# Optimization experiments

Hardware: AMD Instinct MI355X
Metric: run time of the kernel (lower is better)

Reference implementation:

```python
"""Hybrid interleaved decoder trunk: 4 post-norm (DeepNorm) residual layers.

Layer i uses token mixer (i mod 2):
  0 -> gated DeltaNet (short causal conv on q/k/v, per-head decay, chunked delta rule)
  1 -> differential attention (two causal softmax maps per head, learned lambda, rotary)
Every token mixer is followed by a gated ConvFFN (causal depthwise conv, width 3).
x <- LayerNorm(alpha * x + sublayer(x)), alpha = (2*DEPTH)^(1/4).

Inputs:  x (BATCH, SEQ, D_MODEL) float32, positions (BATCH, SEQ) int32, per-layer weights.
Output:  (BATCH, SEQ, D_MODEL).
"""
import math
import jax, jax.numpy as jnp
from jax import lax

D_MODEL = 1024
BATCH = 32
SEQ = 2048
DEPTH = 4

N_MIXERS = 2
N_GDN_LAYERS = (DEPTH + 1) // 2
N_DIFF_LAYERS = DEPTH // 2

GDN_HEADS = 8
GDN_DK = 128
GDN_DV = 128
GDN_QK = GDN_HEADS * GDN_DK
GDN_V = GDN_HEADS * GDN_DV
GDN_CONV = 4
GDN_CHUNK = 64
GDN_IN = 2 * GDN_QK + 2 * GDN_V + 2 * GDN_HEADS

DIFF_HEADS = 8
DIFF_HD = D_MODEL // (2 * DIFF_HEADS)
DIFF_IN = 3 * D_MODEL
DIFF_Q_BLOCK = 128
ROPE_THETA = 10000.0

FFN_HIDDEN = 2816
FFN_CONV = 3

DEEPNORM_ALPHA = (2.0 * DEPTH) ** 0.25
DEEPNORM_BETA = (8.0 * DEPTH) ** -0.25
LN_EPS = 1e-5
RMS_EPS = 1e-6


def layer_norm(x, g, b):
    xf = x.astype(jnp.float32)
    mu = jnp.mean(xf, -1, keepdims=True)
    var = jnp.mean(jnp.square(xf - mu), -1, keepdims=True)
    return ((xf - mu) * lax.rsqrt(var + LN_EPS)).astype(x.dtype) * g + b


def rms_norm(x, w):
    xf = x.astype(jnp.float32)
    return (xf * lax.rsqrt(jnp.mean(xf * xf, -1, keepdims=True) + RMS_EPS)).astype(x.dtype) * w


def l2_norm(x):
    xf = x.astype(jnp.float32)
    return xf * lax.rsqrt(jnp.sum(xf * xf, -1, keepdims=True) + RMS_EPS)


def causal_dwconv(x, w):
    """Causal depthwise conv over positions. x [B,T,C], w [K,C]; y_t = sum_j w[j] x_{t-K+1+j}."""
    K = w.shape[0]
    T = x.shape[1]
    xp = jnp.pad(x, ((0, 0), (K - 1, 0), (0, 0)))
    y = xp[:, K - 1:K - 1 + T] * w[K - 1]
    for j in range(K - 1):
        y = y + xp[:, j:j + T] * w[j]
    return y


def rope_tables(positions, head_dim):
    inv_freq = ROPE_THETA ** (-jnp.arange(0, head_dim, 2, dtype=jnp.float32) / head_dim)
    ang = positions.astype(jnp.float32)[..., None] * inv_freq
    return jnp.cos(ang)[:, :, None, None, :], jnp.sin(ang)[:, :, None, None, :]


def apply_rope(x, cos, sin):
    """Rotate-half rotary on the last axis. x [B,T,H,2,hd], cos/sin [B,T,1,1,hd/2]."""
    xf = x.astype(jnp.float32)
    x1, x2 = jnp.split(xf, 2, -1)
    return jnp.concatenate([x1 * cos - x2 * sin, x2 * cos + x1 * sin], -1).astype(x.dtype)


def gated_delta_rule_chunked(q, k, v, g, beta):
    """S_t = exp(g_t) (I - b_t k_t k_t^T) S_{t-1} + b_t k_t v_t^T,  o_t = S_t^T q_t / sqrt(dk).
    q,k [B,T,H,dk] (unit norm), v [B,T,H,dv], g [B,T,H] (log decay <= 0), beta [B,T,H]."""
    f32 = jnp.float32
    B, T, H, dk = q.shape
    dv = v.shape[-1]
    C = GDN_CHUNK
    N = T // C

    def to_chunks(t):
        t = t.astype(f32).reshape((B, N, C, H) + t.shape[3:])
        return jnp.moveaxis(t, (1, 3), (0, 2))

    q = to_chunks(q) * (dk ** -0.5)
    k = to_chunks(k)
    v = to_chunks(v)
    beta = to_chunks(beta)
    gc = jnp.cumsum(to_chunks(g), axis=-1)
    causal = jnp.tril(jnp.ones((C, C), bool))
    strict = jnp.tril(jnp.ones((C, C), bool), -1)
    decay = jnp.exp(jnp.where(causal, gc[..., :, None] - gc[..., None, :], -jnp.inf))

    kb = k * beta[..., None]
    low = jnp.where(strict, jnp.einsum('nbhid,nbhjd->nbhij', kb, k) * decay, 0.0)
    a_mat = low + jnp.eye(C, dtype=f32)
    rhs = jnp.concatenate([v * beta[..., None], kb * jnp.exp(gc)[..., None]], -1)
    sol = lax.linalg.triangular_solve(a_mat, rhs, left_side=True, lower=True, unit_diagonal=True)
    u, w = sol[..., :dv], sol[..., dv:]

    attn_intra = jnp.where(causal, jnp.einsum('nbhid,nbhjd->nbhij', q, k) * decay, 0.0)
    q_dec = q * jnp.exp(gc)[..., None]
    g_last = gc[..., -1]
    k_dec = k * jnp.exp(g_last[..., None] - gc)[..., None]

    def step(S, xs):
        q_i, k_i, u_i, w_i, a_i, gl = xs
        v_new = u_i - jnp.einsum('bhcd,bhde->bhce', w_i, S)
        o = jnp.einsum('bhcd,bhde->bhce', q_i, S) + jnp.einsum('bhij,bhje->bhie', a_i, v_new)
        S = S * jnp.exp(gl)[..., None, None] + jnp.einsum('bhcd,bhce->bhde', k_i, v_new)
        return S, o

    S0 = jnp.zeros((B, H, dk, dv), f32)
    _, o = lax.scan(step, S0, (q_dec, k_dec, u, w, attn_intra, g_last))
    return jnp.moveaxis(o, (0, 2), (1, 3)).reshape(B, T, H, dv)


def gated_deltanet(x, w_in, conv_w, a_log, dt_bias, norm_w, w_out):
    B, T, _ = x.shape
    h = x @ w_in
    s0 = 2 * GDN_QK + GDN_V
    qkv, gate, a, b = jnp.split(h, [s0, s0 + GDN_V, s0 + GDN_V + GDN_HEADS], axis=-1)
    qkv = jax.nn.silu(causal_dwconv(qkv, conv_w))
    q, k, v = jnp.split(qkv, [GDN_QK, 2 * GDN_QK], axis=-1)
    q = l2_norm(q.reshape(B, T, GDN_HEADS, GDN_DK))
    k = l2_norm(k.reshape(B, T, GDN_HEADS, GDN_DK))
    v = v.reshape(B, T, GDN_HEADS, GDN_DV)
    beta = jax.nn.sigmoid(b.astype(jnp.float32))
    g = -jnp.exp(a_log.astype(jnp.float32)) * jax.nn.softplus(a.astype(jnp.float32) + dt_bias.astype(jnp.float32))
    o = gated_delta_rule_chunked(q, k, v, g, beta).astype(x.dtype)
    o = rms_norm(o, norm_w) * jax.nn.silu(gate.reshape(B, T, GDN_HEADS, GDN_DV))
    return o.reshape(B, T, GDN_V) @ w_out


def diff_attention(x, cos, sin, w_in, lam_q1, lam_k1, lam_q2, lam_k2, subln_w, w_out, lambda_init):
    B, T, _ = x.shape
    q, k, v = jnp.split(x @ w_in, 3, axis=-1)
    q = apply_rope(q.reshape(B, T, DIFF_HEADS, 2, DIFF_HD), cos, sin)
    k = apply_rope(k.reshape(B, T, DIFF_HEADS, 2, DIFF_HD), cos, sin)
    v = v.reshape(B, T, DIFF_HEADS, 2 * DIFF_HD)
    f32 = jnp.float32
    lam = (jnp.exp(jnp.sum(lam_q1.astype(f32) * lam_k1.astype(f32)))
           - jnp.exp(jnp.sum(lam_q2.astype(f32) * lam_k2.astype(f32))) + lambda_init)
    nb = T // DIFF_Q_BLOCK
    q_blocks = jnp.moveaxis(q.reshape(B, nb, DIFF_Q_BLOCK, DIFF_HEADS, 2, DIFF_HD), 1, 0)
    kpos = jnp.arange(T)
    scale = DIFF_HD ** -0.5

    def block(args):
        q_blk, i = args
        s = jnp.einsum('bqhcd,bkhcd->bhcqk', q_blk, k, preferred_element_type=f32) * scale
        qpos = i * DIFF_Q_BLOCK + jnp.arange(DIFF_Q_BLOCK)
        s = jnp.where(kpos[None, :] <= qpos[:, None], s, -jnp.inf)
        p = jax.nn.softmax(s, axis=-1)
        p = p[:, :, 0] - lam * p[:, :, 1]
        return jnp.einsum('bhqk,bkhe->bqhe', p.astype(v.dtype), v)

    o = lax.map(block, (q_blocks, jnp.arange(nb)))
    o = jnp.moveaxis(o, 0, 1).reshape(B, T, DIFF_HEADS, 2 * DIFF_HD)
    o = rms_norm(o, subln_w) * (1.0 - lambda_init)
    return o.reshape(B, T, D_MODEL) @ w_out


def conv_ffn(x, w_up, conv_w, conv_b, w_down):
    h = causal_dwconv(x @ w_up, conv_w) + conv_b
    a, b = jnp.split(h, 2, axis=-1)
    return (jax.nn.silu(a) * b) @ w_down


def setup_inputs(seed: int = 0) -> dict:
    key = jax.random.key(seed)
    ks = jax.random.split(key, 24)
    f32 = jnp.float32
    nrm = lambda k, shape, s: jax.random.normal(k, shape, f32) * s
    x = jax.random.normal(ks[0], (BATCH, SEQ, D_MODEL), f32)
    offset = jax.random.randint(ks[1], (BATCH, 1), 0, 4096, dtype=jnp.int32)
    positions = offset + jnp.arange(SEQ, dtype=jnp.int32)[None, :]
    ng, nd = N_GDN_LAYERS, N_DIFF_LAYERS
    conv_ch = 2 * GDN_QK + GDN_V
    dt = jnp.exp(jax.random.uniform(ks[2], (ng, GDN_HEADS), f32, math.log(1e-3), math.log(1e-1)))
    return {
        "x": x,
        "positions": positions,
        "gdn_w_in": nrm(ks[3], (ng, D_MODEL, GDN_IN), D_MODEL ** -0.5),
        "gdn_conv_w": nrm(ks[4], (ng, GDN_CONV, conv_ch), GDN_CONV ** -0.5),
        "gdn_a_log": jnp.log(jax.random.uniform(ks[5], (ng, GDN_HEADS), f32, 1.0, 16.0)),
        "gdn_dt_bias": dt + jnp.log(-jnp.expm1(-dt)),
        "gdn_norm_w": 1.0 + nrm(ks[6], (ng, GDN_DV), 0.02),
        "gdn_w_out": nrm(ks[7], (ng, GDN_V, D_MODEL), GDN_V ** -0.5 * DEEPNORM_BETA),
        "diff_w_in": nrm(ks[8], (nd, D_MODEL, DIFF_IN), D_MODEL ** -0.5),
        "diff_lam_q1": nrm(ks[9], (nd, DIFF_HD), 0.1),
        "diff_lam_k1": nrm(ks[10], (nd, DIFF_HD), 0.1),
        "diff_lam_q2": nrm(ks[11], (nd, DIFF_HD), 0.1),
        "diff_lam_k2": nrm(ks[12], (nd, DIFF_HD), 0.1),
        "diff_subln_w": 1.0 + nrm(ks[13], (nd, 2 * DIFF_HD), 0.02),
        "diff_w_out": nrm(ks[14], (nd, D_MODEL, D_MODEL), D_MODEL ** -0.5 * DEEPNORM_BETA),
        "ffn_w_up": nrm(ks[15], (DEPTH, D_MODEL, 2 * FFN_HIDDEN), D_MODEL ** -0.5),
        "ffn_conv_w": nrm(ks[16], (DEPTH, FFN_CONV, 2 * FFN_HIDDEN), FFN_CONV ** -0.5),
        "ffn_conv_b": nrm(ks[17], (DEPTH, 2 * FFN_HIDDEN), 0.01),
        "ffn_w_down": nrm(ks[18], (DEPTH, FFN_HIDDEN, D_MODEL), FFN_HIDDEN ** -0.5 * DEEPNORM_BETA),
        "ln_mix_g": 1.0 + nrm(ks[19], (DEPTH, D_MODEL), 0.02),
        "ln_mix_b": nrm(ks[20], (DEPTH, D_MODEL), 0.01),
        "ln_ffn_g": 1.0 + nrm(ks[21], (DEPTH, D_MODEL), 0.02),
        "ln_ffn_b": nrm(ks[22], (DEPTH, D_MODEL), 0.01),
    }


def reference(x, positions, gdn_w_in, gdn_conv_w, gdn_a_log, gdn_dt_bias, gdn_norm_w, gdn_w_out,
              diff_w_in, diff_lam_q1, diff_lam_k1, diff_lam_q2, diff_lam_k2, diff_subln_w, diff_w_out,
              ffn_w_up, ffn_conv_w, ffn_conv_b, ffn_w_down, ln_mix_g, ln_mix_b, ln_ffn_g, ln_ffn_b):
    cos, sin = rope_tables(positions, DIFF_HD)
    for i in range(DEPTH):
        j = i // N_MIXERS
        if i % N_MIXERS == 0:
            m = gated_deltanet(x, gdn_w_in[j], gdn_conv_w[j], gdn_a_log[j], gdn_dt_bias[j],
                               gdn_norm_w[j], gdn_w_out[j])
        else:
            lambda_init = 0.8 - 0.6 * math.exp(-0.3 * i)
            m = diff_attention(x, cos, sin, diff_w_in[j], diff_lam_q1[j], diff_lam_k1[j],
                               diff_lam_q2[j], diff_lam_k2[j], diff_subln_w[j], diff_w_out[j],
                               lambda_init)
        x = layer_norm(DEEPNORM_ALPHA * x + m, ln_mix_g[i], ln_mix_b[i])
        f = conv_ffn(x, ffn_w_up[i], ffn_conv_w[i], ffn_conv_b[i], ffn_w_down[i])
        x = layer_norm(DEEPNORM_ALPHA * x + f, ln_ffn_g[i], ln_ffn_b[i])
    return x
```

## Files before the change

kernel.hip:

```cpp
#include <hip/hip_runtime.h>
#include <hip/hip_cooperative_groups.h>
#include <cstdio>
#include <cstdint>
namespace cg = cooperative_groups;
#ifndef PROBE_REP
#define PROBE_REP 0
#endif
#define REPS(k) for (int rep_ = 0; rep_ < ((PROBE_REP) == (k) ? 2 : 1); ++rep_)
namespace pg8 {
#define PG8_LAS __attribute__((address_space(3)))
typedef unsigned short bf16_t;
typedef short bf16x8 __attribute__((ext_vector_type(8)));
typedef float f32x4 __attribute__((ext_vector_type(4)));
typedef unsigned u32x4 __attribute__((ext_vector_type(4)));
constexpr int BM = 256, BK = 64, HALF = 128, HTB = HALF * BK * 2  , STAGE_BYTES = 8 * HTB, NXCD = 8, WGM = 8;

__host__ __device__ __forceinline__ int lds_byte(int r, int c) { const int st = (r >> 4) * 2 + (c >> 5), rr = r & 15, cc = c & 31, ob = rr * 64 + cc * 2; return st * 1024 + (ob ^ (((ob >> 9) & 1) << 5)); }
__host__ __device__ __forceinline__ void stage_rc(int b, int& R, int& C) { const int st = b / 1024, sb = b % 1024, swz = sb ^ (((sb >> 9) & 1) << 5); R = (st >> 1) * 16 + swz / 64; C = (st & 1) * 32 + (swz % 64) / 2; }
__host__ __device__ __forceinline__ int perm32(int rho) { const int n = rho >> 4, i = rho & 15; return 8 * (i >> 2) + 4 * n + (i & 3); }

struct Unit { int pm, pn; };
struct Gemm { const bf16_t* A; const bf16_t* Bt; int M, N, K, lda; };

struct StaticOrder {
    int nM, nN, nwg, G, c;
    __host__ __device__ void init(int M, int N, int G_, int c_) { nM = M / BM; nN = N / BM; nwg = nM * nN; G = G_; c = c_; }
    __host__ __device__ bool next(int i, Unit& u) const {
        const long L = (long)i * G + c; if (L >= nwg) return false;
        int wgid = (int)L; { const int q = nwg / NXCD, r = nwg % NXCD, xcd = wgid % NXCD, off = wgid / NXCD; wgid = (xcd < r ? xcd * (q + 1) : r * (q + 1) + (xcd - r) * q) + off; }
        const int nig = WGM * nN, gid = wgid / nig, fm = gid * WGM, gsz = (nM - fm) < WGM ? (nM - fm) : WGM;
        u.pm = fm + ((wgid % nig) % gsz); u.pn = (wgid % nig) / gsz; return true;
    }
    __device__ __forceinline__ void a_ready(const Unit&) const {}
    __device__ __forceinline__ void done(const Unit&) const {}
};
typedef float f32x2 __attribute__((ext_vector_type(2)));
typedef __bf16 bf16x2v __attribute__((ext_vector_type(2)));
__device__ __forceinline__ unsigned cvt_pk_bf16(float lo, float hi) { f32x2 v = {lo, hi}; bf16x2v b = __builtin_convertvector(v, bf16x2v); return __builtin_bit_cast(unsigned, b); }

struct EpiBf16 {
    static constexpr bool PERM = true, AFTER_DRAIN = false;
    bf16_t* O; int ldc;
    __device__ __forceinline__ void operator()(const f32x4 (&acc)[2][2][4][2], const Unit& u, int wr, int wc, int fr, int fq) const {
        const int row0 = u.pm * BM + wr * 64 + fr; const int col0 = u.pn * BM + wc * 32 + 8 * fq;
#pragma unroll
        for (int ai = 0; ai < 2; ++ai)
#pragma unroll
            for (int m = 0; m < 4; ++m) { bf16_t* rowp = O + (size_t)(row0 + ai * HALF + m * 16) * ldc + col0;
#pragma unroll
                for (int bj = 0; bj < 2; ++bj) { const f32x4 v0 = acc[ai][bj][m][0], v1 = acc[ai][bj][m][1];
                    u32x4 w; w.x = cvt_pk_bf16(v0[0], v0[1]); w.y = cvt_pk_bf16(v0[2], v0[3]); w.z = cvt_pk_bf16(v1[0], v1[1]); w.w = cvt_pk_bf16(v1[2], v1[3]);
                    *(u32x4*)(rowp + bj * HALF) = w; } }
    }
};
struct EpiResid {
    static constexpr bool PERM = false, AFTER_DRAIN = false;
    const float* base; float* out; int ldc; float alpha;
    __device__ __forceinline__ void operator()(const f32x4 (&acc)[2][2][4][2], const Unit& u, int wr, int wc, int fr, int fq) const {
        const int col0 = u.pn * BM + wc * 32 + 4 * fq;
#pragma unroll
        for (int ai = 0; ai < 2; ++ai)
#pragma unroll
            for (int m = 0; m < 4; ++m) { const int r = ai * HALF + wr * 64 + m * 16 + fr; const size_t off = (size_t)(u.pm * BM + r) * ldc + col0;
#pragma unroll
                for (int bj = 0; bj < 2; ++bj)
#pragma unroll
                    for (int n = 0; n < 2; ++n) { const f32x4 bs = *(const f32x4*)(base + off + bj * HALF + n * 16); const f32x4 o = bs * alpha + acc[ai][bj][m][n];
                        *(f32x4*)(out + off + bj * HALF + n * 16) = o; }
                asm volatile("" ::: "memory"); }
    }
};

__device__ __forceinline__ float dpp_ror1(float v) { float r; asm volatile("s_nop 1\n\tv_mov_b32_dpp %0, %1 row_ror:1 row_mask:0xf bank_mask:0xf" : "=&v"(r) : "v"(v)); return r; }
__device__ __forceinline__ float dpp_ror2(float v) { float r; asm volatile("s_nop 1\n\tv_mov_b32_dpp %0, %1 row_ror:2 row_mask:0xf bank_mask:0xf" : "=&v"(r) : "v"(v)); return r; }
__device__ __forceinline__ float silu_f(float x) { return x / (1.f + __expf(-x)); }
struct EpiFfnAct {
    static constexpr bool PERM = true, AFTER_DRAIN = false;
    bf16_t* ACT; const float* cw; const float* cb; float* HALO; float* HALO2; PG8_LAS float* hl;
    __device__ __forceinline__ void operator()(const f32x4 (&acc)[2][2][4][2], const Unit& u, int wr, int wc, int fr, int fq) const {
        const int cc0 = wc * 32 + 8 * fq, colA = u.pn * 128 + cc0;
        if (fr >= 14) {
#pragma unroll
            for (int ai = 0; ai < 2; ++ai) { PG8_LAS float* hp = hl + ((2 * ai + wr) * 2 + (fr - 14)) * 256 + cc0;
#pragma unroll
                for (int bj = 0; bj < 2; ++bj)
#pragma unroll
                    for (int n = 0; n < 2; ++n) *(PG8_LAS f32x4*)(hp + bj * 128 + 4 * n) = acc[ai][bj][3][n]; }
            if (wr == 1) { float* gp = HALO + ((size_t)u.pm * 2 + (fr - 14)) * 5632 + colA;
#pragma unroll
                for (int bj = 0; bj < 2; ++bj)
#pragma unroll
                    for (int n = 0; n < 2; ++n) *(f32x4*)(gp + bj * 2816 + 4 * n) = acc[1][bj][3][n]; }
        }
        if (fr < 2 && wr == 0) { float* gp = HALO2 + ((size_t)u.pm * 2 + fr) * 5632 + colA;
#pragma unroll
            for (int bj = 0; bj < 2; ++bj)
#pragma unroll
                for (int n = 0; n < 2; ++n) *(f32x4*)(gp + bj * 2816 + 4 * n) = acc[0][bj][0][n]; }
        asm volatile("s_waitcnt lgkmcnt(0)" ::: "memory"); __builtin_amdgcn_s_barrier(); asm volatile("" ::: "memory");
#pragma unroll
        for (int n = 0; n < 2; ++n) {
            f32x4 wa[3], wb[3];
#pragma unroll
            for (int j = 0; j < 3; ++j) { wa[j] = *(const f32x4*)(cw + j * 5632 + colA + 4 * n); wb[j] = *(const f32x4*)(cw + j * 5632 + 2816 + colA + 4 * n); }
            const f32x4 ba = *(const f32x4*)(cb + colA + 4 * n), bb = *(const f32x4*)(cb + 2816 + colA + 4 * n);
#pragma unroll
            for (int ai = 0; ai < 2; ++ai) {
                const int strip = 2 * ai + wr;
                f32x4 h1a = {0.f, 0.f, 0.f, 0.f}, h2a = h1a, h1b = h1a, h2b = h1a;
                if (strip > 0) { const PG8_LAS float* hp = hl + ((strip - 1) * 2) * 256 + cc0 + 4 * n;
                    h2a = *(const PG8_LAS f32x4*)hp; h1a = *(const PG8_LAS f32x4*)(hp + 256); h2b = *(const PG8_LAS f32x4*)(hp + 128); h1b = *(const PG8_LAS f32x4*)(hp + 256 + 128); }
#pragma unroll
                for (int m = 0; m < 4; ++m) {
                    const f32x4 ca = acc[ai][0][m][n], cbv = acc[ai][1][m][n];
                    float o[4];
#pragma unroll
                    for (int e = 0; e < 4; ++e) {
                        float x1a, x2a, x1b, x2b;
                        if (m > 0) { x1a = dpp_ror1(acc[ai][0][m > 0 ? m - 1 : 0][n][e]); x2a = dpp_ror2(acc[ai][0][m > 0 ? m - 1 : 0][n][e]); x1b = dpp_ror1(acc[ai][1][m > 0 ? m - 1 : 0][n][e]); x2b = dpp_ror2(acc[ai][1][m > 0 ? m - 1 : 0][n][e]); }
                        else { x1a = h1a[e]; x2a = (fr == 0) ? h2a[e] : h1a[e]; x1b = h1b[e]; x2b = (fr == 0) ? h2b[e] : h1b[e]; }
                        const float r1a = dpp_ror1(ca[e]), r2a = dpp_ror2(ca[e]), r1b = dpp_ror1(cbv[e]), r2b = dpp_ror2(cbv[e]);
                        const float p1a = (fr == 0) ? x1a : r1a, p2a = (fr < 2) ? x2a : r2a;
                        const float p1b = (fr == 0) ? x1b : r1b, p2b = (fr < 2) ? x2b : r2b;
                        const float ya = wa[0][e] * p2a + wa[1][e] * p1a + wa[2][e] * ca[e] + ba[e];
                        const float yb = wb[0][e] * p2b + wb[1][e] * p1b + wb[2][e] * cbv[e] + bb[e];
                        o[e] = silu_f(ya) * yb;
                    }
                    typedef unsigned u32x2 __attribute__((ext_vector_type(2)));
                    u32x2 w; w.x = cvt_pk_bf16(o[0], o[1]); w.y = cvt_pk_bf16(o[2], o[3]);
                    *(u32x2*)(ACT + (size_t)(u.pm * BM + ai * HALF + wr * 64 + m * 16 + fr) * 2816 + colA + 4 * n) = w;
                }
            }
        }
    }
};

template <class Epi, class Sched, bool ALIGN_EPI, bool SP2, int KC, int LDAC>
__device__ __forceinline__ void gemm_phase(PG8_LAS unsigned char* lds, const Gemm g, const Sched& S, const Epi& E) {
    int tid_ = threadIdx.x; asm volatile("" : "+v"(tid_));
    const int tid = tid_, wid = __builtin_amdgcn_readfirstlane(tid >> 6), lane = tid & 63, wr = wid >> 2, wc = wid & 3, fr = lane & 15, fq = lane >> 4;
    constexpr int K = KC, nt = K / BK;
    unsigned voffA[2], voffB[2];
#pragma unroll
    for (int i = 0; i < 2; ++i) { int R, C; stage_rc(tid * 16 + i * 8192, R, C); const int Rb = Epi::PERM ? ((R & ~31) + perm32(R & 31)) : R;
        voffA[i] = (unsigned)(R * LDAC + C) * 2u; voffB[i] = (unsigned)(Rb * K + C) * 2u; }
    const size_t kstep = (size_t)(BK * 2);
    const size_t hstepA = (size_t)HALF * LDAC * 2, hstepB = (size_t)HALF * K * 2;
    const size_t tstepA = 2 * hstepA, tstepB = 2 * hstepB;
    const unsigned ldsw = (unsigned)wid * 1024u;
    const int aoff = lds_byte(wr * 64 + fr, fq * 8), boff = lds_byte(wc * 32 + fr, fq * 8);
#define PG8_SA(b, h) (((b) * 2 + (h)) * HTB)
#define PG8_SB(b, h) ((4 + (b) * 2 + (h)) * HTB)
#define PG8_STAGE(bufoff, gbase, voff) do { _Pragma("unroll") for (int _i = 0; _i < 2; ++_i) \
        __builtin_amdgcn_global_load_lds((const unsigned*)((const char*)(gbase) + (voff)[_i]), (PG8_LAS unsigned*)(lds + (bufoff) + ldsw + _i * 8192), 16, 0, 0); } while (0)
#define PG8_LDA(dst, b, h) do { _Pragma("unroll") for (int m = 0; m < 4; ++m) _Pragma("unroll") for (int k = 0; k < 2; ++k) dst[m][k] = *(const PG8_LAS bf16x8*)(lds + PG8_SA(b, h) + aoff + m * 2048 + k * 1024); } while (0)
#define PG8_LDB(dst, b, h) do { _Pragma("unroll") for (int n = 0; n < 2; ++n) _Pragma("unroll") for (int k = 0; k < 2; ++k) dst[n][k] = *(const PG8_LAS bf16x8*)(lds + PG8_SB(b, h) + boff + n * 2048 + k * 1024); } while (0)
#define PG8_MMA(ai, bj, At, Bt) do { __builtin_amdgcn_s_setprio(1); _Pragma("unroll") for (int m = 0; m < 4; ++m) _Pragma("unroll") for (int n = 0; n < 2; ++n) _Pragma("unroll") for (int k = 0; k < 2; ++k) \
        acc[ai][bj][m][n] = __builtin_amdgcn_mfma_f32_16x16x32_bf16(Bt[n][k], At[m][k], acc[ai][bj][m][n], 0, 0, 0); __builtin_amdgcn_s_setprio(0); } while (0)
#define PG8_WAIT_V(n) asm volatile("s_waitcnt vmcnt(" #n ")" ::: "memory")
#define PG8_WAIT_L(n) asm volatile("s_waitcnt lgkmcnt(" #n ")" ::: "memory")
#define PG8_BAR __builtin_amdgcn_s_barrier()
#define PG8_SCHED __builtin_amdgcn_sched_barrier(0)
    Unit cur, nxt; int ui = 0;
    if (!S.next(0, cur)) return;
    f32x4 acc[2][2][4][2];
#pragma unroll
    for (int a = 0; a < 2; ++a)
#pragma unroll
        for (int b = 0; b < 2; ++b)
#pragma unroll
            for (int m = 0; m < 4; ++m)
#pragma unroll
                for (int n = 0; n < 2; ++n) acc[a][b][m][n] = (f32x4){0.f, 0.f, 0.f, 0.f};
    bf16x8 At[4][2], B0[2][2], B1[2][2];
    const char* cA = (const char*)g.A + (size_t)cur.pm * tstepA; const char* cB = (const char*)g.Bt + (size_t)cur.pn * tstepB;
    S.a_ready(cur);
    if constexpr (SP2) {
        PG8_STAGE(PG8_SB(0, 0), cB, voffB); PG8_STAGE(PG8_SB(0, 1), cB + hstepB, voffB); PG8_STAGE(PG8_SA(0, 0), cA, voffA); PG8_STAGE(PG8_SA(0, 1), cA + hstepA, voffA);
        if (wr == 1) PG8_BAR;
        PG8_WAIT_V(2); PG8_BAR;
        PG8_STAGE(PG8_SB(1, 0), cB + kstep, voffB); PG8_STAGE(PG8_SA(1, 0), cA + kstep, voffA); PG8_STAGE(PG8_SB(1, 1), cB + hstepB + kstep, voffB);
        PG8_WAIT_V(6); PG8_BAR;
    } else {
        PG8_STAGE(PG8_SB(0, 0), cB, voffB); PG8_STAGE(PG8_SA(0, 0), cA, voffA); PG8_STAGE(PG8_SB(0, 1), cB + hstepB, voffB); PG8_STAGE(PG8_SA(0, 1), cA + hstepA, voffA);
        if (wr == 1) PG8_BAR;
        PG8_WAIT_V(4); PG8_BAR;
        PG8_STAGE(PG8_SB(1, 0), cB + kstep, voffB); PG8_STAGE(PG8_SA(1, 0), cA + kstep, voffA); PG8_STAGE(PG8_SB(1, 1), cB + hstepB + kstep, voffB);
        PG8_WAIT_V(6); PG8_BAR;
    }
    for (;;) {
        const bool has_next = S.next(ui + 1, nxt);
        const char* nA = has_next ? (const char*)g.A + (size_t)nxt.pm * tstepA : cA; const char* nB = has_next ? (const char*)g.Bt + (size_t)nxt.pn * tstepB : cB;
        for (int t = 0; t < nt; t += 2) {
            const bool last = (t == nt - 2);
            const char* a1 = cA + (size_t)(t + 1) * kstep;
            const char* a2 = last ? nA : cA + (size_t)(t + 2) * kstep; const char* b2 = last ? nB : cB + (size_t)(t + 2) * kstep;
            const char* a3 = a2 + kstep; const char* b3 = b2 + kstep;
            if (last && has_next) S.a_ready(nxt);
            if constexpr (SP2) {
            PG8_LDB(B0, 0, 0); PG8_LDB(B1, 0, 1); PG8_SCHED; PG8_LDA(At, 0, 0); PG8_STAGE(PG8_SA(1, 1), a1 + hstepA, voffA);
            PG8_WAIT_V(8); PG8_WAIT_L(0); PG8_BAR; PG8_MMA(0, 0, At, B0); PG8_MMA(0, 1, At, B1); PG8_BAR; PG8_SCHED;
            PG8_LDA(At, 0, 1); PG8_STAGE(PG8_SB(0, 0), b2, voffB); PG8_STAGE(PG8_SB(0, 1), b2 + hstepB, voffB); PG8_STAGE(PG8_SA(0, 0), a2, voffA);
            PG8_WAIT_V(8); PG8_WAIT_L(0); PG8_BAR; PG8_MMA(1, 0, At, B0); PG8_MMA(1, 1, At, B1); PG8_BAR; PG8_SCHED;
            PG8_LDB(B0, 1, 0); PG8_LDB(B1, 1, 1); PG8_SCHED; PG8_LDA(At, 1, 0); PG8_STAGE(PG8_SA(0, 1), a2 + hstepA, voffA);
            PG8_WAIT_V(8); PG8_WAIT_L(0); PG8_BAR; PG8_MMA(0, 0, At, B0); PG8_MMA(0, 1, At, B1); PG8_BAR; PG8_SCHED;
            PG8_LDA(At, 1, 1); PG8_STAGE(PG8_SB(1, 0), b3, voffB); PG8_STAGE(PG8_SB(1, 1), b3 + hstepB, voffB); PG8_STAGE(PG8_SA(1, 0), a3, voffA);
            PG8_WAIT_V(8); PG8_WAIT_L(0); PG8_BAR; PG8_MMA(1, 0, At, B0); PG8_MMA(1, 1, At, B1); PG8_BAR; PG8_SCHED;
            } else {
            PG8_LDB(B0, 0, 0); PG8_SCHED; PG8_LDA(At, 0, 0); PG8_STAGE(PG8_SA(1, 1), a1 + hstepA, voffA);
            PG8_WAIT_L(8); PG8_BAR; PG8_WAIT_L(0); PG8_MMA(0, 0, At, B0); PG8_BAR; PG8_SCHED;
            PG8_LDB(B1, 0, 1); PG8_STAGE(PG8_SB(0, 0), b2, voffB);
            PG8_BAR; PG8_WAIT_L(0); PG8_MMA(0, 1, At, B1); PG8_BAR;
            PG8_LDA(At, 0, 1); PG8_STAGE(PG8_SA(0, 0), a2, voffA);
            PG8_BAR; PG8_WAIT_L(0); PG8_MMA(1, 0, At, B0); PG8_BAR; PG8_SCHED;
            PG8_STAGE(PG8_SB(0, 1), b2 + hstepB, voffB);
            PG8_WAIT_V(6); PG8_BAR; PG8_MMA(1, 1, At, B1); PG8_BAR;
            PG8_LDB(B0, 1, 0); PG8_SCHED; PG8_LDA(At, 1, 0); PG8_STAGE(PG8_SA(0, 1), a2 + hstepA, voffA);
            PG8_WAIT_L(8); PG8_BAR; PG8_WAIT_L(0); PG8_MMA(0, 0, At, B0); PG8_BAR; PG8_SCHED;
            PG8_LDB(B1, 1, 1); PG8_STAGE(PG8_SB(1, 0), b3, voffB);
            PG8_BAR; PG8_WAIT_L(0); PG8_MMA(0, 1, At, B1); PG8_BAR;
            PG8_LDA(At, 1, 1); PG8_STAGE(PG8_SA(1, 0), a3, voffA);
            PG8_BAR; PG8_WAIT_L(0); PG8_MMA(1, 0, At, B0); PG8_BAR; PG8_SCHED;
            PG8_STAGE(PG8_SB(1, 1), b3 + hstepB, voffB);
            PG8_WAIT_V(6); PG8_BAR; PG8_MMA(1, 1, At, B1); PG8_BAR;
            }
        }
        if constexpr (ALIGN_EPI) { if (wr == 0) PG8_BAR; }
        if constexpr (!Epi::AFTER_DRAIN) { E(acc, cur, wr, wc, fr, fq); S.done(cur); }
        if (!has_next) break;
#pragma unroll
        for (int a = 0; a < 2; ++a)
#pragma unroll
            for (int b = 0; b < 2; ++b)
#pragma unroll
                for (int m = 0; m < 4; ++m)
#pragma unroll
                    for (int n = 0; n < 2; ++n) acc[a][b][m][n] = (f32x4){0.f, 0.f, 0.f, 0.f};
        cur = nxt; cA = nA; cB = nB; ++ui;
        if constexpr (ALIGN_EPI) { if (wr == 1) PG8_BAR; }
    }
    PG8_WAIT_V(0);
    if constexpr (!ALIGN_EPI) { if (wr == 0) PG8_BAR; }
    PG8_BAR;
    if constexpr (Epi::AFTER_DRAIN) { E.fused(acc, cur, wr, wc, fr, fq, lds, wid, lane); S.done(cur); }
#undef PG8_SA
#undef PG8_SB
#undef PG8_STAGE
#undef PG8_LDA
#undef PG8_LDB
#undef PG8_MMA
#undef PG8_WAIT_V
#undef PG8_WAIT_L
#undef PG8_BAR
#undef PG8_SCHED
}
}

#ifdef NO_GEMMB
#define PH_GEMMB if (0)
#else
#define PH_GEMMB
#endif
#ifdef NO_GEMMR
#define PH_GEMMR if (0)
#else
#define PH_GEMMR
#endif
namespace mk {
#define LAS __attribute__((address_space(3)))
typedef unsigned short bf16_t;
typedef short bf16x8 __attribute__((ext_vector_type(8)));
typedef short s16x4 __attribute__((ext_vector_type(4)));
typedef float f32x4 __attribute__((ext_vector_type(4)));
typedef float f32x16 __attribute__((ext_vector_type(16)));
typedef unsigned u32x4 __attribute__((ext_vector_type(4)));
typedef unsigned u32x2 __attribute__((ext_vector_type(2)));
using pg8::cvt_pk_bf16;

constexpr int NB = 32, T = 2048, D = 1024, M = NB * T, DEPTH = 4;
constexpr int NWAVES = 8, NTHR = 512;
constexpr int GDN_N = 4112, GDN_NMAIN = 4096, DIFF_N = 3072, FFN_H = 2816, FFN_N = 5632;
constexpr float LN_EPS = 1e-5f, RMS_EPS = 1e-6f;
constexpr float ALPHA = 1.6817928305074290f;
constexpr float LOG2E = 1.4426950408889634f;
constexpr int MH = M / 2;

constexpr size_t MiB = 1u << 20;
constexpr size_t WS_W = 2 * MiB;
constexpr size_t W_GWIN = 0, W_GWAB = W_GWIN + 2ull * 4096 * 1024 * 2, W_GWOUT = W_GWAB + 2ull * 16 * 1024 * 2, W_DWIN = W_GWOUT + 2ull * 1024 * 1024 * 2,
                 W_DWOUT = W_DWIN + 2ull * 3072 * 1024 * 2, W_FUP = W_DWOUT + 2ull * 1024 * 1024 * 2, W_FDOWN = W_FUP + 4ull * 5632 * 1024 * 2, W_END = W_FDOWN + 4ull * 1024 * 2816 * 2;
static_assert(WS_W + W_END <= 106 * MiB, "weights region");
constexpr size_t WS_GB = 106 * MiB;
constexpr size_t WS_XN = 112 * MiB;
constexpr size_t WS_H = 240 * MiB;
constexpr size_t WS_ACT = WS_H;
constexpr size_t WS_HALO = WS_H + 352 * MiB;
constexpr size_t WS_HALO2 = WS_HALO + 12 * MiB;
constexpr size_t WS_UT = WS_H + 512 * MiB;
constexpr size_t WS_WN = WS_UT + 128 * MiB;
constexpr size_t WS_VT = WS_H + 384 * MiB;
constexpr size_t WS_O = WS_VT + 128 * MiB;
constexpr size_t WS_END = WS_WN + 128 * MiB;
static_assert(WS_END <= 1024 * MiB, "workspace map");
constexpr int LDS_BYTES = 131072 + 2048 + 8192;

__device__ __forceinline__ float bf2f(unsigned short h) { return __uint_as_float((unsigned)h << 16); }
__device__ __forceinline__ unsigned short f2bf(float f) { return (unsigned short)(cvt_pk_bf16(f, 0.f) & 0xffffu); }
__device__ __forceinline__ float wave_sum(float v) {
#pragma unroll
    for (int o = 1; o < 64; o <<= 1) v += __shfl_xor(v, o);
    return v;
}
__device__ __forceinline__ float silu(float x) { return x / (1.f + __expf(-x)); }
__device__ __forceinline__ void unpack8(const u32x4 v, float (&o)[8]) {
    o[0] = __uint_as_float(v.x << 16); o[1] = __uint_as_float(v.x & 0xffff0000u); o[2] = __uint_as_float(v.y << 16); o[3] = __uint_as_float(v.y & 0xffff0000u);
    o[4] = __uint_as_float(v.z << 16); o[5] = __uint_as_float(v.z & 0xffff0000u); o[6] = __uint_as_float(v.w << 16); o[7] = __uint_as_float(v.w & 0xffff0000u);
}
__device__ __forceinline__ u32x4 pack8(const float (&o)[8]) { u32x4 w; w.x = cvt_pk_bf16(o[0], o[1]); w.y = cvt_pk_bf16(o[2], o[3]); w.z = cvt_pk_bf16(o[4], o[5]); w.w = cvt_pk_bf16(o[6], o[7]); return w; }
__device__ __forceinline__ int crow(int r, int hi) { return (r & 3) + 8 * (r >> 2) + 4 * hi; }
#define LDS_WAIT() asm volatile("s_waitcnt lgkmcnt(0)" ::: "memory")
#define MK_IDS() int tid_ = threadIdx.x; asm volatile("" : "+v"(tid_));   \
    const int tid = tid_, lane = tid & 63, wid = __builtin_amdgcn_readfirstlane(tid >> 6); const int G_ = gridDim.x, gw = blockIdx.x * NWAVES + wid, NGW = G_ * NWAVES, gt = blockIdx.x * NTHR + tid, NGT = G_ * NTHR; \
    (void)lane; (void)wid; (void)gw; (void)NGW; (void)gt; (void)NGT

template <bool UPPERM = false> __device__ __forceinline__ void transpose_item(const float* W, int ldw, int K, int nblk, bf16_t* WT, LAS float* scr, int item, int lane) {
    const int kb = item / nblk, nb = item % nblk, k0 = 64 * kb, n0 = 32 * nb;
    const int r0 = UPPERM ? (n0 < FFN_H ? 256 * (n0 >> 7) + (n0 & 127) : 256 * ((n0 - FFN_H) >> 7) + 128 + ((n0 - FFN_H) & 127)) : n0;
#pragma unroll 8
    for (int i = 0; i < 32; ++i) { const int kk = 2 * i + (lane >> 5); scr[kk * 33 + (lane & 31)] = W[(size_t)(k0 + kk) * ldw + n0 + (lane & 31)]; }
    LDS_WAIT();
    const int c = lane & 7;
#pragma unroll
    for (int j = 0; j < 4; ++j) { const int n = (lane >> 3) + 8 * j; const LAS float* s = scr + (8 * c) * 33 + n;
        u32x4 o; o.x = cvt_pk_bf16(s[0 * 33], s[1 * 33]); o.y = cvt_pk_bf16(s[2 * 33], s[3 * 33]); o.z = cvt_pk_bf16(s[4 * 33], s[5 * 33]); o.w = cvt_pk_bf16(s[6 * 33], s[7 * 33]);
        *(u32x4*)(WT + (size_t)(r0 + n) * K + k0 + 8 * c) = o; }
    LDS_WAIT();
}

#define XB_TMO      128
#define XB_XCNT(j)  (256  + 64 * (j))
#define XB_XSUB(j)  (1280 + 64 * (j))
#define XB_XGEN(j)  (2304 + 64 * (j))
#define XB_TOP      3328
#define XB_TOPGEN   3392
#define XCD_BAR_WORDS 3456
#define XB_SPIN_CAP (1u << 18)

__device__ __forceinline__ unsigned xb_ld(unsigned* p)              { return __hip_atomic_load(p, __ATOMIC_RELAXED, __HIP_MEMORY_SCOPE_AGENT); }
__device__ __forceinline__ unsigned xb_add(unsigned* p, unsigned v) { return __hip_atomic_fetch_add(p, v, __ATOMIC_RELAXED, __HIP_MEMORY_SCOPE_AGENT); }
__device__ __forceinline__ unsigned xb_xcc_id() { return (unsigned)__builtin_amdgcn_s_getreg((3 << 11) | 20) & 0xFu; }
#define XB_SPIN(cond, bar) do { unsigned _sp = 0; while (cond) { __builtin_amdgcn_s_sleep(1); \
    if ((++_sp & 255u) == 0u) { if (xb_ld(&(bar)[XB_TMO])) break; if (_sp > XB_SPIN_CAP) { atomicAdd(&(bar)[XB_TMO], 1u); break; } } } } while (0)

struct XcdBarrier {
    unsigned* bar; unsigned x;
    volatile LAS unsigned* st;
};

__device__ __forceinline__ XcdBarrier xcd_barrier_post(unsigned* bar, volatile LAS unsigned* st) {
    XcdBarrier b; b.bar = bar; b.x = xb_xcc_id(); b.st = st;
    if (threadIdx.x == 0) (void)xb_add(&bar[XB_XCNT(b.x)], 1u);
    return b;
}
__device__ __forceinline__ void xcd_barrier_complete(unsigned* bar, unsigned x, unsigned& nloc, unsigned& nx) {
    const unsigned G = gridDim.x * gridDim.y * gridDim.z;
    unsigned sum, cnt, mine, sp = 0u;
    for (;;) {
        sum = 0u; cnt = 0u; mine = 0u;
#pragma unroll
        for (unsigned j = 0; j < 16; ++j) { const unsigned c = xb_ld(&bar[XB_XCNT(j)]); sum += c; cnt += (c > 0u) ? 1u : 0u; mine = (j == x) ? c : mine; }
        if (sum == G) break;
        __builtin_amdgcn_s_sleep(1);
        if ((++sp & 255u) == 0u) { if (xb_ld(&bar[XB_TMO])) break; if (sp > XB_SPIN_CAP) { atomicAdd(&bar[XB_TMO], 1u); break; } }
    }
    nloc = mine > 0u ? mine : 1u; nx = cnt > 0u ? cnt : 1u;
}

__device__ __forceinline__ void xcd_barrier(const XcdBarrier& b) {
    asm volatile("s_waitcnt vmcnt(0)" ::: "memory");
    __syncthreads();
    if (threadIdx.x == 0) {
        unsigned* bar = b.bar;
        __builtin_amdgcn_s_waitcnt(0);
        unsigned nloc = b.st[0], nx = b.st[1];
        if (nloc == 0u) { xcd_barrier_complete(bar, b.x, nloc, nx); b.st[0] = nloc; b.st[1] = nx; }
        const unsigned old = xb_add(&bar[XB_XSUB(b.x)], 1u);
        const unsigned gen = old / nloc;
        if (old + 1u == (gen + 1u) * nloc) {
            __builtin_amdgcn_fence(__ATOMIC_RELEASE, "agent");
            asm volatile("s_waitcnt vmcnt(0)" ::: "memory");
            const unsigned og = xb_add(&bar[XB_TOP], 1u);
            const unsigned tg = og / nx;
            if (og + 1u == (tg + 1u) * nx) xb_add(&bar[XB_TOPGEN], 1u);
            else XB_SPIN(xb_ld(&bar[XB_TOPGEN]) == tg, bar);
            __builtin_amdgcn_fence(__ATOMIC_ACQUIRE, "agent");
            xb_add(&bar[XB_XGEN(b.x)], 1u);
            asm volatile("s_waitcnt vmcnt(0)" ::: "memory");
        } else {
            XB_SPIN(xb_ld(&bar[XB_XGEN(b.x)]) == gen, bar);
            __builtin_amdgcn_fence(__ATOMIC_ACQUIRE, "agent");
            asm volatile("s_waitcnt vmcnt(0)" ::: "memory");
        }
    }
    __syncthreads();
}

struct Params {
    const float* in[23];
    const int* positions;
    float* out;
    unsigned char* ws;
};

__device__ __forceinline__ void prologue(const Params& p, LAS unsigned char* lds) {
    MK_IDS(); const int wave = wid;
    LAS float* scr = (LAS float*)(lds + wave * 16384);
    unsigned char* wsw = p.ws + WS_W;
    constexpr int I_GWIN = 16 * 128, I_SQ = 16 * 32, I_DWIN = 16 * 96, I_FUP = 16 * 176, I_FDN = 44 * 32;
    constexpr int NITEMS = 2 * I_GWIN + 2 * I_SQ + 2 * I_DWIN + 2 * I_SQ + 4 * I_FUP + 4 * I_FDN;
    for (int it = gw; it < NITEMS; it += NGW) {
        int r = it;
        if (r < 2 * I_GWIN) { const int j = r / I_GWIN; r %= I_GWIN; transpose_item(p.in[2] + (size_t)j * 1024 * GDN_N, GDN_N, 1024, 128, (bf16_t*)(wsw + W_GWIN) + (size_t)j * 4096 * 1024, scr, r, lane); continue; } r -= 2 * I_GWIN;
        if (r < 2 * I_SQ) { const int j = r / I_SQ; r %= I_SQ; transpose_item(p.in[7] + (size_t)j * 1024 * 1024, 1024, 1024, 32, (bf16_t*)(wsw + W_GWOUT) + (size_t)j * 1024 * 1024, scr, r, lane); continue; } r -= 2 * I_SQ;
        if (r < 2 * I_DWIN) { const int j = r / I_DWIN; r %= I_DWIN; transpose_item(p.in[8] + (size_t)j * 1024 * DIFF_N, DIFF_N, 1024, 96, (bf16_t*)(wsw + W_DWIN) + (size_t)j * 3072 * 1024, scr, r, lane); continue; } r -= 2 * I_DWIN;
        if (r < 2 * I_SQ) { const int j = r / I_SQ; r %= I_SQ; transpose_item(p.in[14] + (size_t)j * 1024 * 1024, 1024, 1024, 32, (bf16_t*)(wsw + W_DWOUT) + (size_t)j * 1024 * 1024, scr, r, lane); continue; } r -= 2 * I_SQ;
        if (r < 4 * I_FUP) { const int j = r / I_FUP; r %= I_FUP; transpose_item<true>(p.in[15] + (size_t)j * 1024 * FFN_N, FFN_N, 1024, 176, (bf16_t*)(wsw + W_FUP) + (size_t)j * 5632 * 1024, scr, r, lane); continue; } r -= 4 * I_FUP;
        { const int j = r / I_FDN; r %= I_FDN; transpose_item(p.in[18] + (size_t)j * 2816 * 1024, 1024, 2816, 32, (bf16_t*)(wsw + W_FDOWN) + (size_t)j * 1024 * 2816, scr, r, lane); }
    }
    for (int e = gt; e < 2 * 16 * 1024; e += NGT) { const int j = e >> 14, n = (e >> 10) & 15, k = e & 1023;
        ((bf16_t*)(wsw + W_GWAB))[e] = f2bf(p.in[2][(size_t)j * 1024 * GDN_N + (size_t)k * GDN_N + GDN_NMAIN + n]); }
    const f32x4* x4 = (const f32x4*)p.in[0]; u32x4* xn = (u32x4*)(p.ws + WS_XN);
    for (int e = gt; e < M * D / 8; e += NGT) { const f32x4 a = x4[2 * e], b = x4[2 * e + 1]; u32x4 w; w.x = cvt_pk_bf16(a[0], a[1]); w.y = cvt_pk_bf16(a[2], a[3]); w.z = cvt_pk_bf16(b[0], b[1]); w.w = cvt_pk_bf16(b[2], b[3]); xn[e] = w; }
}

__device__ __forceinline__ void ln_phase(float* X, bf16_t* XN, const float* g, const float* b) {
    MK_IDS();
    f32x4 gv[4], bv[4];
#pragma unroll
    for (int j = 0; j < 4; ++j) { gv[j] = ((const f32x4*)g)[lane + 64 * j]; bv[j] = ((const f32x4*)b)[lane + 64 * j]; }
    for (int m = gw; m < M; m += NGW) {
        f32x4* xr = (f32x4*)(X + (size_t)m * D) + lane;
        f32x4 v[4]; float s = 0.f;
#pragma unroll
        for (int j = 0; j < 4; ++j) { v[j] = xr[64 * j]; s += (v[j][0] + v[j][1]) + (v[j][2] + v[j][3]); }
        const float mean = wave_sum(s) * (1.f / D); float s2 = 0.f;
#pragma unroll
        for (int j = 0; j < 4; ++j) { v[j] = v[j] - mean; s2 += (v[j][0] * v[j][0] + v[j][1] * v[j][1]) + (v[j][2] * v[j][2] + v[j][3] * v[j][3]); }
        const float rstd = 1.f / sqrtf(wave_sum(s2) * (1.f / D) + LN_EPS);
        u32x2* o8 = (u32x2*)(XN + (size_t)m * D) + lane;
#pragma unroll
        for (int j = 0; j < 4; ++j) { const f32x4 o = v[j] * rstd * gv[j] + bv[j]; xr[64 * j] = o; u32x2 w; w.x = cvt_pk_bf16(o[0], o[1]); w.y = cvt_pk_bf16(o[2], o[3]); o8[64 * j] = w; }
    }
}

__device__ __forceinline__ void ffn_fixup_phase(bf16_t* ACT, const float* HALO, const float* HALO2, const float* cw, const float* cb) {
    MK_IDS();
    constexpr int NCG = FFN_H / 4;
    for (int item = gt; item < (M / 256) * NCG; item += NGT) {
        const int pm = item / NCG, col = (item % NCG) * 4;
        if ((pm & 7) == 0) continue;
        f32x4 wa[3], wb[3];
#pragma unroll
        for (int j = 0; j < 3; ++j) { wa[j] = *(const f32x4*)(cw + j * FFN_N + col); wb[j] = *(const f32x4*)(cw + j * FFN_N + FFN_H + col); }
        const f32x4 ba = *(const f32x4*)(cb + col), bb = *(const f32x4*)(cb + FFN_H + col);
        const float* hp = HALO + (size_t)(pm - 1) * 2 * FFN_N + col; const float* h2 = HALO2 + (size_t)pm * 2 * FFN_N + col;
        const f32x4 am2 = *(const f32x4*)hp, am1 = *(const f32x4*)(hp + FFN_N), a0 = *(const f32x4*)h2, a1 = *(const f32x4*)(h2 + FFN_N);
        const f32x4 bm2 = *(const f32x4*)(hp + FFN_H), bm1 = *(const f32x4*)(hp + FFN_N + FFN_H), b0 = *(const f32x4*)(h2 + FFN_H), b1 = *(const f32x4*)(h2 + FFN_N + FFN_H);
        float o0[4], o1[4];
#pragma unroll
        for (int e = 0; e < 4; ++e) {
            o0[e] = silu(wa[0][e] * am2[e] + wa[1][e] * am1[e] + wa[2][e] * a0[e] + ba[e]) * (wb[0][e] * bm2[e] + wb[1][e] * bm1[e] + wb[2][e] * b0[e] + bb[e]);
            o1[e] = silu(wa[0][e] * am1[e] + wa[1][e] * a0[e] + wa[2][e] * a1[e] + ba[e]) * (wb[0][e] * bm1[e] + wb[1][e] * b0[e] + wb[2][e] * b1[e] + bb[e]);
        }
        u32x2 w; w.x = cvt_pk_bf16(o0[0], o0[1]); w.y = cvt_pk_bf16(o0[2], o0[3]); *(u32x2*)(ACT + (size_t)(pm * 256) * FFN_H + col) = w;
        w.x = cvt_pk_bf16(o1[0], o1[1]); w.y = cvt_pk_bf16(o1[2], o1[3]); *(u32x2*)(ACT + (size_t)(pm * 256 + 1) * FFN_H + col) = w;
    }
}

__device__ __forceinline__ void gdn_ab_phase(const bf16_t* XN, const bf16_t* wabT  , const float* a_log, const float* dt_bias, float* G, float* BETA) {
    MK_IDS();
    const int n = lane & 15, q4 = lane >> 4, h = n & 7;
    const float al = -__expf(a_log[h]), db = dt_bias[h];
    for (int it = gw; it < M / 16; it += NGW) {
        const int m0 = it * 16;
        f32x4 acc = {0.f, 0.f, 0.f, 0.f};
        const bf16_t* ap = XN + (size_t)(m0 + n) * D + 8 * q4;
        const bf16_t* bp = wabT + (size_t)n * D + 8 * q4;
#pragma unroll 8
        for (int ks = 0; ks < 32; ++ks) { const bf16x8 a = *(const bf16x8*)(ap + 32 * ks), b = *(const bf16x8*)(bp + 32 * ks); acc = __builtin_amdgcn_mfma_f32_16x16x32_bf16(a, b, acc, 0, 0, 0); }
#pragma unroll
        for (int i = 0; i < 4; ++i) { const int m = m0 + 4 * q4 + i; const float v = acc[i];
            if (n < 8) { const float x = v + db; const float sp = x > 20.f ? x : log1pf(__expf(x)); G[(size_t)m * 8 + h] = al * sp; }
            else BETA[(size_t)m * 8 + h] = 1.f / (1.f + __expf(-v)); }
    }
}

__device__ __forceinline__ void conv_silu16(const bf16_t* hp, int t, const LAS float* cw, float (&y)[16]) {
#pragma unroll
    for (int c = 0; c < 16; ++c) y[c] = 0.f;
#pragma unroll
    for (int j = 0; j < 4; ++j) {
        if (t - 3 + j >= 0) {
            float x[16];
            const bf16_t* rp = hp + (ptrdiff_t)(j - 3) * GDN_NMAIN;
            { float t8[8]; unpack8(*(const u32x4*)rp, t8);
#pragma unroll
              for (int c = 0; c < 8; ++c) x[c] = t8[c];
              unpack8(*(const u32x4*)(rp + 8), t8);
#pragma unroll
              for (int c = 0; c < 8; ++c) x[8 + c] = t8[c]; }
#pragma unroll
            for (int q = 0; q < 4; ++q) { const f32x4 w = *(const LAS f32x4*)(cw + j * 128 + 4 * q);
#pragma unroll
                for (int e = 0; e < 4; ++e) y[4 * q + e] += w[e] * x[4 * q + e]; }
        }
    }
#pragma unroll
    for (int c = 0; c < 16; ++c) y[c] = silu(y[c]);
}
__device__ __forceinline__ float sumsq16_8lanes(const float (&y)[16]) {
    float s = 0.f;
#pragma unroll
    for (int c = 0; c < 16; ++c) s += y[c] * y[c];
    s += __shfl_xor(s, 1); s += __shfl_xor(s, 2); s += __shfl_xor(s, 4);
    return s;
}
__device__ __forceinline__ void pack16(const float (&y)[16], u32x4& a, u32x4& b) {
    a.x = cvt_pk_bf16(y[0], y[1]); a.y = cvt_pk_bf16(y[2], y[3]); a.z = cvt_pk_bf16(y[4], y[5]); a.w = cvt_pk_bf16(y[6], y[7]);
    b.x = cvt_pk_bf16(y[8], y[9]); b.y = cvt_pk_bf16(y[10], y[11]); b.z = cvt_pk_bf16(y[12], y[13]); b.w = cvt_pk_bf16(y[14], y[15]);
}
__device__ __forceinline__ void unpack16(const u32x4 a, const u32x4 b, float (&y)[16]) {
    float t8[8]; unpack8(a, t8);
#pragma unroll
    for (int c = 0; c < 8; ++c) y[c] = t8[c];
    unpack8(b, t8);
#pragma unroll
    for (int c = 0; c < 8; ++c) y[8 + c] = t8[c];
}
__device__ __forceinline__ bf16x8 lds_frag16(const LAS unsigned char* p) { return *(const LAS bf16x8*)p; }
__device__ __forceinline__ bf16x8 lds_frag8x2(const LAS unsigned char* p0, const LAS unsigned char* p1) {
    const s16x4 a = *(const LAS s16x4*)p0, b = *(const LAS s16x4*)p1; return (bf16x8){a[0], a[1], a[2], a[3], b[0], b[1], b[2], b[3]};
}

constexpr int GA_GC = 0, GA_BT = 256, GA_CW = 512, GA_Q = GA_CW + 3 * 4 * 128 * 4, GA_K = GA_Q + 64 * 272, GA_LT = GA_K + 64 * 272, GA_END = GA_LT + 8 * 8192;
static_assert(GA_END <= 131072 && GA_LT % 16 == 0, "GDN phase A LDS map");
constexpr int GB_GC = 0, GB_BT = 256, GB_Q = 512, GB_KB = GB_Q + 64 * 272, GB_VB = GB_KB + 64 * 272, GB_KD = GB_VB + 64 * 272, GB_T = GB_KD + 128 * 144, GB_AT = GB_T + 64 * 144, GB_O = GB_AT + 64 * 144, GB_END = GB_O + 64 * 528;
static_assert(GB_END <= 131072 && GB_O % 16 == 0, "GDN phase B LDS map");

template <int I, int J> __device__ __forceinline__ void inv_row(float& s0, float& s1, const float lr, const float (&t)[64]) {
    if constexpr (J + 8 <= I) {
        int a0, a1, a2, a3, a4, a5, a6, a7;
        asm volatile("v_readlane_b32 %2, %10, %19\n\tv_readlane_b32 %3, %10, %19+1\n\tv_readlane_b32 %4, %10, %19+2\n\tv_readlane_b32 %5, %10, %19+3\n\t"
                     "v_readlane_b32 %6, %10, %19+4\n\tv_readlane_b32 %7, %10, %19+5\n\tv_readlane_b32 %8, %10, %19+6\n\tv_readlane_b32 %9, %10, %19+7\n\t"
                     "v_fma_f32 %0, -%11, %2, %0\n\tv_fma_f32 %1, -%12, %3, %1\n\tv_fma_f32 %0, -%13, %4, %0\n\tv_fma_f32 %1, -%14, %5, %1\n\t"
                     "v_fma_f32 %0, -%15, %6, %0\n\tv_fma_f32 %1, -%16, %7, %1\n\tv_fma_f32 %0, -%17, %8, %0\n\tv_fma_f32 %1, -%18, %9, %1"
                     : "+v"(s0), "+v"(s1), "=&s"(a0), "=&s"(a1), "=&s"(a2), "=&s"(a3), "=&s"(a4), "=&s"(a5), "=&s"(a6), "=&s"(a7)
                     : "v"(lr), "v"(t[J]), "v"(t[J + 1]), "v"(t[J + 2]), "v"(t[J + 3]), "v"(t[J + 4]), "v"(t[J + 5]), "v"(t[J + 6]), "v"(t[J + 7]), "i"(J));
        inv_row<I, J + 8>(s0, s1, lr, t);
    } else {
#pragma unroll
        for (int j = J; j < I; ++j) { const float lj = __int_as_float(__builtin_amdgcn_readlane(__float_as_int(lr), j)); if (j & 1) s1 -= lj * t[j]; else s0 -= lj * t[j]; }
    }
}
template <int I0> __device__ __forceinline__ void inv_rows8(const LAS float* Lp, const float flane, float (&t)[64]) {
    float lr[8];
#pragma unroll
    for (int k = 0; k < 8; ++k) lr[k] = Lp[((I0 + k) * (I0 + k - 1)) / 2];
#define INV_ROW(k) { float s0 = 1.f - fminf(fabsf(flane - (float)(I0 + k)), 1.f), s1 = 0.f; inv_row<I0 + k, 0>(s0, s1, lr[k], t); t[I0 + k] = s0 + s1; }
    INV_ROW(0) INV_ROW(1) INV_ROW(2) INV_ROW(3) INV_ROW(4) INV_ROW(5) INV_ROW(6) INV_ROW(7)
#undef INV_ROW
}

__device__ __forceinline__ void gdn_phase_a(bf16_t* H, const float* G, const float* BETA, const float* convw  , bf16_t* TG, bf16_t* ATT, LAS unsigned char* lds) {
    MK_IDS();
    LAS float* gcs = (LAS float*)(lds + GA_GC); LAS float* bts = (LAS float*)(lds + GA_BT); LAS float* cwl = (LAS float*)(lds + GA_CW);
    for (int bh = blockIdx.x; bh < 256; bh += gridDim.x) {
        const int b = bh >> 3, h = bh & 7;
        __syncthreads();
        for (int e = tid; e < 3 * 4 * 128; e += NTHR) { const int ten = e / 512, tap = (e >> 7) & 3, c = e & 127; cwl[e] = convw[tap * 3072 + ten * 1024 + h * 128 + c]; }
        __syncthreads();
        for (int sg = 3; sg >= 0; --sg) {
            for (int k = 7; k >= 0; --k) {
                const int n = sg * 8 + k, it = n * 256 + bh, m0 = b * T + n * 64;
                if (wid == 0) { const float g = G[(size_t)(m0 + lane) * 8 + h]; float c = g;
#pragma unroll
                    for (int o = 1; o < 64; o <<= 1) { const float t = __shfl_up(c, o); if (lane >= o) c += t; }
                    gcs[lane] = c; bts[lane] = BETA[(size_t)(m0 + lane) * 8 + h]; }
                const int r = tid >> 3, c0 = (tid & 7) * 16, t = n * 64 + r; bf16_t* hp = H + (size_t)(m0 + r) * GDN_NMAIN + h * 128 + c0;
                u32x4 st[6];
                {   float y[16];
                    conv_silu16(hp, t, cwl + c0, y);
                    { const float rinv = rsqrtf(sumsq16_8lanes(y) + RMS_EPS) * 0.08838834764831845f;
#pragma unroll
                      for (int c = 0; c < 16; ++c) y[c] *= rinv; pack16(y, st[0], st[1]); }
                    conv_silu16(hp + 1024, t, cwl + 512 + c0, y);
                    { const float rinv = rsqrtf(sumsq16_8lanes(y) + RMS_EPS);
#pragma unroll
                      for (int c = 0; c < 16; ++c) y[c] *= rinv; pack16(y, st[2], st[3]); }
                    conv_silu16(hp + 2048, t, cwl + 1024 + c0, y);
                    pack16(y, st[4], st[5]);
                    *(LAS u32x4*)(lds + GA_Q + r * 272 + c0 * 2) = st[0]; *(LAS u32x4*)(lds + GA_Q + r * 272 + c0 * 2 + 16) = st[1];
                    *(LAS u32x4*)(lds + GA_K + r * 272 + c0 * 2) = st[2]; *(LAS u32x4*)(lds + GA_K + r * 272 + c0 * 2 + 16) = st[3];
                }
                __syncthreads();
                *(u32x4*)hp = st[0]; *(u32x4*)(hp + 8) = st[1]; *(u32x4*)(hp + 1024) = st[2]; *(u32x4*)(hp + 1024 + 8) = st[3]; *(u32x4*)(hp + 2048) = st[4]; *(u32x4*)(hp + 2048 + 8) = st[5];
                {
                    const int which = wid >> 2, bi = (wid >> 1) & 1, bj = wid & 1, l31 = lane & 31, hi = lane >> 5;
                    LAS float* Lt = (LAS float*)(lds + GA_LT + k * 8192);
                    f32x16 acc = {};
                    if (!(bi == 0 && bj == 1)) {
                        const LAS unsigned char* ap = lds + (which ? GA_Q : GA_K) + (32 * bi + l31) * 272 + hi * 16;
                        const LAS unsigned char* bp = lds + GA_K + (32 * bj + l31) * 272 + hi * 16;
#pragma unroll
                        for (int ks = 0; ks < 8; ++ks) acc = __builtin_amdgcn_mfma_f32_32x32x16_bf16(lds_frag16(ap + ks * 32), lds_frag16(bp + ks * 32), acc, 0, 0, 0);
                    }
                    const int j = 32 * bj + l31; const float gcj = gcs[j];
#pragma unroll
                    for (int rr = 0; rr < 16; ++rr) { const int i = 32 * bi + crow(rr, hi); const float dec = __expf(fminf(gcs[i] - gcj, 0.f));
                        if (which == 0) { if (i > j) Lt[(i * (i - 1)) / 2 + j] = bts[i] * acc[rr] * dec; }
                        else ATT[((size_t)it * 64 + i) * 64 + j] = f2bf((i >= j) ? acc[rr] * dec : 0.f); }
                }
                __syncthreads();
            }
            {
                float t[64]; const float flane = (float)lane;
                const LAS float* Lp = (const LAS float*)(lds + GA_LT + wid * 8192) + lane; asm volatile("" : "+v"(Lp));
                inv_rows8<0>(Lp, flane, t); inv_rows8<8>(Lp, flane, t); inv_rows8<16>(Lp, flane, t); inv_rows8<24>(Lp, flane, t);
                inv_rows8<32>(Lp, flane, t); inv_rows8<40>(Lp, flane, t); inv_rows8<48>(Lp, flane, t); inv_rows8<56>(Lp, flane, t);
                bf16_t* tp = TG + (size_t)((sg * 8 + wid) * 256 + bh) * 4096 + lane;
#pragma unroll
                for (int i = 0; i < 64; ++i) tp[i * 64] = f2bf(t[i]);
            }
        }
    }
    __syncthreads();
}

__device__ __forceinline__ void gdn_phase_b(bf16_t* H, const float* G, const float* BETA, const float* normw  , const bf16_t* TG, const bf16_t* ATT, LAS unsigned char* lds) {
    MK_IDS();
    LAS float* gcs = (LAS float*)(lds + GB_GC); LAS float* bts = (LAS float*)(lds + GB_BT);
    const int n16 = lane & 15, q4 = lane >> 4;
    for (int bh = blockIdx.x; bh < 256; bh += gridDim.x) {
        const int b = bh >> 3, h = bh & 7;
        f32x4 S[8];
#pragma unroll
        for (int s = 0; s < 8; ++s) S[s] = (f32x4){0.f, 0.f, 0.f, 0.f};
        for (int n = 0; n < 32; ++n) {
            const int it = n * 256 + bh, m0 = b * T + n * 64;
            const int r = tid >> 3, c0 = (tid & 7) * 16; bf16_t* hp = H + (size_t)(m0 + r) * GDN_NMAIN + h * 128 + c0;
            const u32x4 q0 = *(const u32x4*)hp, q1 = *(const u32x4*)(hp + 8), k0 = *(const u32x4*)(hp + 1024), k1 = *(const u32x4*)(hp + 1024 + 8), v0 = *(const u32x4*)(hp + 2048), v1 = *(const u32x4*)(hp + 2048 + 8);
            const u32x4 tt = ((const u32x4*)(TG + (size_t)it * 4096))[tid], aa = ((const u32x4*)(ATT + (size_t)it * 4096))[tid];
            if (wid == 0) { float c = G[(size_t)(m0 + lane) * 8 + h];
#pragma unroll
                for (int o = 1; o < 64; o <<= 1) { const float t = __shfl_up(c, o); if (lane >= o) c += t; }
                gcs[lane] = c; bts[lane] = BETA[(size_t)(m0 + lane) * 8 + h]; }
            __syncthreads();
            const float glast = gcs[63];
            {   const float gcr = gcs[r], btr = bts[r], eg = __expf(gcr), ekd = __expf(glast - gcr);
                float y[16]; u32x4 a, bq;
                unpack16(q0, q1, y);
#pragma unroll
                for (int c = 0; c < 16; ++c) y[c] *= eg;
                pack16(y, a, bq); *(LAS u32x4*)(lds + GB_Q + r * 272 + c0 * 2) = a; *(LAS u32x4*)(lds + GB_Q + r * 272 + c0 * 2 + 16) = bq;
                unpack16(k0, k1, y);
#pragma unroll
                for (int c = 0; c < 16; ++c) *(LAS bf16_t*)(lds + GB_KD + (c0 + c) * 144 + r * 2) = f2bf(y[c] * ekd);
                { const float sc = btr * eg;
#pragma unroll
                  for (int c = 0; c < 16; ++c) y[c] *= sc; }
                pack16(y, a, bq); *(LAS u32x4*)(lds + GB_KB + r * 272 + c0 * 2) = a; *(LAS u32x4*)(lds + GB_KB + r * 272 + c0 * 2 + 16) = bq;
                unpack16(v0, v1, y);
#pragma unroll
                for (int c = 0; c < 16; ++c) y[c] *= btr;
                pack16(y, a, bq); *(LAS u32x4*)(lds + GB_VB + r * 272 + c0 * 2) = a; *(LAS u32x4*)(lds + GB_VB + r * 272 + c0 * 2 + 16) = bq;
                *(LAS u32x4*)(lds + GB_T + (tid >> 3) * 144 + (tid & 7) * 16) = tt;
                *(LAS u32x4*)(lds + GB_AT + (tid >> 3) * 144 + (tid & 7) * 16) = aa;
            }
            __syncthreads();
            {
                bf16x8 Sf[4];
#pragma unroll
                for (int ks = 0; ks < 4; ++ks) { u32x4 w; w.x = cvt_pk_bf16(S[2 * ks][0], S[2 * ks][1]); w.y = cvt_pk_bf16(S[2 * ks][2], S[2 * ks][3]);
                    w.z = cvt_pk_bf16(S[2 * ks + 1][0], S[2 * ks + 1][1]); w.w = cvt_pk_bf16(S[2 * ks + 1][2], S[2 * ks + 1][3]); Sf[ks] = __builtin_bit_cast(bf16x8, w); }
                f32x4 rr[4];
#pragma unroll
                for (int mt = 0; mt < 4; ++mt) {
                    const LAS unsigned char* vp = lds + GB_VB + (16 * mt + 4 * q4) * 272 + (16 * wid + n16) * 2;
                    rr[mt] = (f32x4){-bf2f(*(const LAS bf16_t*)vp), -bf2f(*(const LAS bf16_t*)(vp + 272)), -bf2f(*(const LAS bf16_t*)(vp + 544)), -bf2f(*(const LAS bf16_t*)(vp + 816))};
                    const LAS unsigned char* ap = lds + GB_KB + (16 * mt + n16) * 272 + 8 * q4;
#pragma unroll
                    for (int ks = 0; ks < 4; ++ks) rr[mt] = __builtin_amdgcn_mfma_f32_16x16x32_bf16(lds_frag8x2(ap + ks * 64, ap + ks * 64 + 32), Sf[ks], rr[mt], 0, 0, 0);
                }
                bf16x8 Rf[2];
#pragma unroll
                for (int kt = 0; kt < 2; ++kt) { u32x4 w; w.x = cvt_pk_bf16(-rr[2 * kt][0], -rr[2 * kt][1]); w.y = cvt_pk_bf16(-rr[2 * kt][2], -rr[2 * kt][3]);
                    w.z = cvt_pk_bf16(-rr[2 * kt + 1][0], -rr[2 * kt + 1][1]); w.w = cvt_pk_bf16(-rr[2 * kt + 1][2], -rr[2 * kt + 1][3]); Rf[kt] = __builtin_bit_cast(bf16x8, w); }
                f32x4 vn[4];
#pragma unroll
                for (int mt = 0; mt < 4; ++mt) { vn[mt] = (f32x4){0.f, 0.f, 0.f, 0.f};
                    const LAS unsigned char* tp = lds + GB_T + (16 * mt + n16) * 144 + 8 * q4;
#pragma unroll
                    for (int kt = 0; kt < 2; ++kt) if (kt == 0 || mt >= 2) vn[mt] = __builtin_amdgcn_mfma_f32_16x16x32_bf16(lds_frag8x2(tp + kt * 64, tp + kt * 64 + 32), Rf[kt], vn[mt], 0, 0, 0); }
                bf16x8 Vf[2];
#pragma unroll
                for (int kt = 0; kt < 2; ++kt) { u32x4 w; w.x = cvt_pk_bf16(vn[2 * kt][0], vn[2 * kt][1]); w.y = cvt_pk_bf16(vn[2 * kt][2], vn[2 * kt][3]);
                    w.z = cvt_pk_bf16(vn[2 * kt + 1][0], vn[2 * kt + 1][1]); w.w = cvt_pk_bf16(vn[2 * kt + 1][2], vn[2 * kt + 1][3]); Vf[kt] = __builtin_bit_cast(bf16x8, w); }
#pragma unroll
                for (int mt = 0; mt < 4; ++mt) {
                    f32x4 o = {0.f, 0.f, 0.f, 0.f};
                    const LAS unsigned char* qp = lds + GB_Q + (16 * mt + n16) * 272 + 8 * q4;
#pragma unroll
                    for (int ks = 0; ks < 4; ++ks) o = __builtin_amdgcn_mfma_f32_16x16x32_bf16(lds_frag8x2(qp + ks * 64, qp + ks * 64 + 32), Sf[ks], o, 0, 0, 0);
                    const LAS unsigned char* atp = lds + GB_AT + (16 * mt + n16) * 144 + 8 * q4;
#pragma unroll
                    for (int kt = 0; kt < 2; ++kt) if (kt == 0 || mt >= 2) o = __builtin_amdgcn_mfma_f32_16x16x32_bf16(lds_frag8x2(atp + kt * 64, atp + kt * 64 + 32), Vf[kt], o, 0, 0, 0);
#pragma unroll
                    for (int i = 0; i < 4; ++i) *(LAS float*)(lds + GB_O + (16 * mt + 4 * q4 + i) * 528 + (16 * wid + n16) * 4) = o[i];
                }
                const float eg = __expf(glast);
#pragma unroll
                for (int st = 0; st < 8; ++st) { S[st] = S[st] * eg;
                    const LAS unsigned char* kp = lds + GB_KD + (16 * st + n16) * 144 + 8 * q4;
#pragma unroll
                    for (int kt = 0; kt < 2; ++kt) S[st] = __builtin_amdgcn_mfma_f32_16x16x32_bf16(lds_frag8x2(kp + kt * 64, kp + kt * 64 + 32), Vf[kt], S[st], 0, 0, 0); }
            }
            __syncthreads();
            {
                float o[16];
#pragma unroll
                for (int q = 0; q < 4; ++q) { const f32x4 v = *(const LAS f32x4*)(lds + GB_O + r * 528 + (c0 + 4 * q) * 4); o[4 * q] = v[0]; o[4 * q + 1] = v[1]; o[4 * q + 2] = v[2]; o[4 * q + 3] = v[3]; }
                const float rstd = rsqrtf(sumsq16_8lanes(o) * (1.f / 128.f) + RMS_EPS);
                float gt[16]; unpack16(*(const u32x4*)(hp + 3072), *(const u32x4*)(hp + 3072 + 8), gt);
                float res[16];
#pragma unroll
                for (int c = 0; c < 16; ++c) res[c] = o[c] * rstd * normw[c0 + c] * silu(gt[c]);
                u32x4 a, bq; pack16(res, a, bq);
                *(u32x4*)(hp + 2048) = a; *(u32x4*)(hp + 2048 + 8) = bq;
            }
        }
        __syncthreads();
    }
}

__device__ __forceinline__ void diff_prep_phase(bf16_t* H  , const int* positions, bf16_t* VT  , LAS unsigned char* lds) {
    MK_IDS();
    for (int item = gt; item < M * 4; item += NGT) {
        const int m = item >> 2, g4 = item & 3; const float pos = (float)positions[m];
        float cs[8], sn[8];
#pragma unroll
        for (int e = 0; e < 8; ++e) { const float inv = exp2f(-(float)(8 * g4 + e) * (13.287712379549449f / 32.f)); sincosf(pos * inv, &sn[e], &cs[e]); }
        bf16_t* rowp = H + (size_t)m * DIFF_N + 8 * g4;
#pragma unroll 4
        for (int blk = 0; blk < 32; ++blk) {
            bf16_t* p1 = rowp + (blk >> 4) * 1024 + (blk & 15) * 64; const float sc = (blk < 16) ? 0.125f * LOG2E : 1.f;
            float x1[8], x2[8], y1[8], y2[8]; unpack8(*(const u32x4*)p1, x1); unpack8(*(const u32x4*)(p1 + 32), x2);
#pragma unroll
            for (int e = 0; e < 8; ++e) { y1[e] = (x1[e] * cs[e] - x2[e] * sn[e]) * sc; y2[e] = (x2[e] * cs[e] + x1[e] * sn[e]) * sc; }
            *(u32x4*)p1 = pack8(y1); *(u32x4*)(p1 + 32) = pack8(y2);
        }
    }
    LAS unsigned char* scr = lds + wid * 16384;
    for (int item = gw; item < NB * 32 * 16; item += NGW) {
        const int dvh = item & 1, h = (item >> 1) & 7, tb = (item >> 4) & 31, b = item >> 9;
        const bf16_t* src = H + ((size_t)b * T + tb * 64) * DIFF_N + 2048 + h * 128 + dvh * 64;
#pragma unroll
        for (int i = 0; i < 8; ++i) { const int row = (lane >> 3) + 8 * i, ch = lane & 7; *(LAS u32x4*)(scr + row * 144 + ch * 16) = *(const u32x4*)(src + (size_t)row * DIFF_N + ch * 8); }
        LDS_WAIT();
        bf16_t* dst = VT + (((size_t)b * 8 + h) * 128 + dvh * 64 + lane) * T + tb * 64;
#pragma unroll
        for (int k = 0; k < 8; ++k) { unsigned short v[8];
#pragma unroll
            for (int e = 0; e < 8; ++e) v[e] = *(const LAS bf16_t*)(scr + (8 * k + e) * 144 + lane * 2);
            u32x4 w; w.x = v[0] | ((unsigned)v[1] << 16); w.y = v[2] | ((unsigned)v[3] << 16); w.z = v[4] | ((unsigned)v[5] << 16); w.w = v[6] | ((unsigned)v[7] << 16);
            *(u32x4*)(dst + 8 * k) = w; }
        LDS_WAIT();
    }
}

constexpr int AT_STAGE = 36864, AT_K = 0, AT_V = 64 * 272;
__device__ __forceinline__ void diff_attn_phase(const bf16_t* H, const bf16_t* VT, bf16_t* O, const float* lq1, const float* lk1, const float* lq2, const float* lk2, const float* subw, float lambda_init,
                                                LAS unsigned char* lds) {
    MK_IDS();
    const float lam = __expf(wave_sum(lq1[lane] * lk1[lane])) - __expf(wave_sum(lq2[lane] * lk2[lane])) + lambda_init;
    const int c = wid >> 2, rg = wid & 3, l31 = lane & 31, hi = lane >> 5;
    for (int bh = blockIdx.x; bh < 256; bh += gridDim.x) {
        const int b = bh >> 3, h = bh & 7;
        const bf16_t* Kg = H + (size_t)b * T * DIFF_N + 1024 + h * 128;
        const bf16_t* Vg = VT + (size_t)bh * 128 * T;
        for (int ui = 0; ui < 16; ++ui) {
            const int qb = (ui & 1) ? (15 - (ui >> 1)) : (ui >> 1);
            const int q0w = 128 * qb + 32 * rg, nt = 2 * qb + 2;
            bf16x8 qf[4];
            { const bf16_t* qp = H + ((size_t)b * T + q0w + l31) * DIFF_N + h * 128 + c * 64 + 8 * hi;
#pragma unroll
              for (int d0 = 0; d0 < 4; ++d0) qf[d0] = *(const bf16x8*)(qp + 16 * d0); }
            f32x16 o[4];
#pragma unroll
            for (int d = 0; d < 4; ++d) o[d] = (f32x16){};
            float mrun = -1e30f, lrun = 0.f;
            u32x4 pk[2], pv[2];
#define AT_LOAD(j) do { _Pragma("unroll") for (int i_ = 0; i_ < 2; ++i_) { const int ci = tid + 512 * i_; \
                pk[i_] = *(const u32x4*)(Kg + (size_t)((j) * 64 + (ci >> 4)) * DIFF_N + (ci & 15) * 8); \
                pv[i_] = *(const u32x4*)(Vg + (size_t)(ci >> 3) * T + (j) * 64 + (ci & 7) * 8); } } while (0)
            AT_LOAD(0);
            for (int j = 0; j < nt; ++j) {
                LAS unsigned char* st = lds + (j & 1) * AT_STAGE;
#pragma unroll
                for (int i_ = 0; i_ < 2; ++i_) { const int ci = tid + 512 * i_;
                    *(LAS u32x4*)(st + AT_K + (ci >> 4) * 272 + (ci & 15) * 16) = pk[i_];
                    *(LAS u32x4*)(st + AT_V + (ci >> 3) * 144 + (ci & 7) * 16) = pv[i_]; }
                __syncthreads();
                if (j + 1 < nt) AT_LOAD(j + 1);
                if (64 * j <= q0w + 31) {
                    f32x16 p[2];
#pragma unroll
                    for (int kb = 0; kb < 2; ++kb) { p[kb] = (f32x16){};
                        const LAS unsigned char* kp = st + AT_K + (32 * kb + l31) * 272 + c * 128 + hi * 16;
#pragma unroll
                        for (int d0 = 0; d0 < 4; ++d0) p[kb] = __builtin_amdgcn_mfma_f32_32x32x16_bf16(lds_frag16(kp + d0 * 32), qf[d0], p[kb], 0, 0, 0); }
                    if (64 * j + 63 > q0w) {
                        const int q = q0w + l31;
#pragma unroll
                        for (int kb = 0; kb < 2; ++kb)
#pragma unroll
                            for (int r = 0; r < 16; ++r) { const int kv = 64 * j + 32 * kb + crow(r, hi); if (kv > q) p[kb][r] = -1e30f; }
                    }
                    float mx = p[0][0];
#pragma unroll
                    for (int kb = 0; kb < 2; ++kb)
#pragma unroll
                        for (int r = 0; r < 16; ++r) mx = fmaxf(mx, p[kb][r]);
                    mx = fmaxf(mx, __shfl_xor(mx, 32));
                    const float mnew = fmaxf(mrun, mx), al = exp2f(mrun - mnew); mrun = mnew;
                    float ls = 0.f;
#pragma unroll
                    for (int kb = 0; kb < 2; ++kb)
#pragma unroll
                        for (int r = 0; r < 16; ++r) { p[kb][r] = exp2f(p[kb][r] - mnew); ls += p[kb][r]; }
                    lrun = lrun * al + ls;
#pragma unroll
                    for (int d = 0; d < 4; ++d) o[d] = o[d] * al;
#pragma unroll
                    for (int kb = 0; kb < 2; ++kb)
#pragma unroll
                        for (int s = 0; s < 2; ++s) {
                            u32x4 w; w.x = cvt_pk_bf16(p[kb][8 * s], p[kb][8 * s + 1]); w.y = cvt_pk_bf16(p[kb][8 * s + 2], p[kb][8 * s + 3]);
                            w.z = cvt_pk_bf16(p[kb][8 * s + 4], p[kb][8 * s + 5]); w.w = cvt_pk_bf16(p[kb][8 * s + 6], p[kb][8 * s + 7]);
                            const bf16x8 pf = __builtin_bit_cast(bf16x8, w);
                            const LAS unsigned char* vp = st + AT_V + l31 * 144 + (32 * kb + 16 * s + 4 * hi) * 2;
#pragma unroll
                            for (int d = 0; d < 4; ++d) o[d] = __builtin_amdgcn_mfma_f32_32x32x16_bf16(lds_frag8x2(vp + d * 32 * 144, vp + d * 32 * 144 + 16), pf, o[d], 0, 0, 0);
                        }
                }
            }
#undef AT_LOAD
            const float ltot = lrun + __shfl_xor(lrun, 32);
            const float inv = (c ? lam : 1.f) / ltot;
            __syncthreads();
            LAS float* xch = (LAS float*)lds + rg * 4096;
            if (c == 1) {
#pragma unroll
                for (int d = 0; d < 4; ++d)
#pragma unroll
                    for (int r = 0; r < 16; ++r) xch[(d * 16 + r) * 64 + lane] = o[d][r] * inv;
            }
            __syncthreads();
            if (c == 0) {
                float ss = 0.f;
#pragma unroll
                for (int d = 0; d < 4; ++d)
#pragma unroll
                    for (int r = 0; r < 16; ++r) { const float v = o[d][r] * inv - xch[(d * 16 + r) * 64 + lane]; o[d][r] = v; ss += v * v; }
                ss += __shfl_xor(ss, 32);
                const float rstd = rsqrtf(ss * (1.f / 128.f) + RMS_EPS) * (1.f - lambda_init);
                bf16_t* op = O + ((size_t)b * T + q0w + l31) * D + h * 128 + 4 * hi;
#pragma unroll
                for (int d = 0; d < 4; ++d)
#pragma unroll
                    for (int g = 0; g < 4; ++g) { const int dv = 32 * d + 8 * g + 4 * hi; const f32x4 sw = *(const f32x4*)(subw + dv);
                        u32x2 w; w.x = cvt_pk_bf16(o[d][4 * g] * rstd * sw[0], o[d][4 * g + 1] * rstd * sw[1]); w.y = cvt_pk_bf16(o[d][4 * g + 2] * rstd * sw[2], o[d][4 * g + 3] * rstd * sw[3]);
                        *(u32x2*)(op + 32 * d + 8 * g) = w; }
            }
            __syncthreads();
        }
    }
}

__global__ void __launch_bounds__(NTHR, 2) fwd_megakernel(Params p) {
    extern __shared__ __attribute__((aligned(16))) unsigned char lds_raw[];
    LAS unsigned char* lds = (LAS unsigned char*)lds_raw;
    cg::grid_group grid = cg::this_grid();
    volatile LAS unsigned* bst = (volatile LAS unsigned*)(lds + 131072 + 1024);
    if (threadIdx.x < 2) bst[threadIdx.x] = 0u;
    __syncthreads();
    const XcdBarrier xbar = xcd_barrier_post((unsigned*)p.ws, bst);
    const int G = gridDim.x;
    unsigned char* ws = p.ws; unsigned char* wsw = ws + WS_W;
    bf16_t* XN = (bf16_t*)(ws + WS_XN); bf16_t* Hb = (bf16_t*)(ws + WS_H);
    float* Gb = (float*)(ws + WS_GB); float* BETAb = Gb + (size_t)M * 8;

#ifndef NO_PRO
    REPS(4) prologue(p, lds);
#endif
    grid.sync();
    for (int layer = 0; layer < DEPTH; ++layer) {
        const int j = layer >> 1;
        const float* resid = (layer == 0) ? p.in[0] : p.out;
        if ((layer & 1) == 0) {
            {   pg8::Gemm g{XN, (const bf16_t*)(wsw + W_GWIN) + (size_t)j * 4096 * 1024, M, GDN_NMAIN, D, D}; pg8::StaticOrder S; S.init(M, GDN_NMAIN, G, (int)blockIdx.x);
                pg8::EpiBf16 E{Hb, GDN_NMAIN};
                REPS(1) PH_GEMMB pg8::gemm_phase<pg8::EpiBf16, pg8::StaticOrder, true, true, D, D>(lds, g, S, E); }
#ifndef NO_AB
            REPS(4) gdn_ab_phase(XN, (const bf16_t*)(wsw + W_GWAB) + (size_t)j * 16 * 1024, p.in[4] + j * 8, p.in[5] + j * 8, Gb, BETAb);
#endif
            xcd_barrier(xbar);
#ifndef NO_GA
            gdn_phase_a(Hb, Gb, BETAb, p.in[3] + (size_t)j * 4 * 3072, (bf16_t*)(ws + WS_XN) + (size_t)32 * 1024 * 1024, (bf16_t*)(ws + WS_XN), lds);
#endif
            xcd_barrier(xbar);
#ifndef NO_GB
            gdn_phase_b(Hb, Gb, BETAb, p.in[6] + j * 128, (const bf16_t*)(ws + WS_XN) + (size_t)32 * 1024 * 1024, (const bf16_t*)(ws + WS_XN), lds);
#endif
            xcd_barrier(xbar);
            {   pg8::Gemm g{Hb + 2048, (const bf16_t*)(wsw + W_GWOUT) + (size_t)j * 1024 * 1024, M, D, D, GDN_NMAIN}; pg8::StaticOrder S; S.init(M, D, G, (int)blockIdx.x);
                pg8::EpiResid E{resid, p.out, D, ALPHA};
                PH_GEMMR pg8::gemm_phase<pg8::EpiResid, pg8::StaticOrder, true, true, D, GDN_NMAIN>(lds, g, S, E); }
        } else {
            const float lambda_init = 0.8f - 0.6f * expf(-0.3f * (float)layer);
            {   pg8::Gemm g{XN, (const bf16_t*)(wsw + W_DWIN) + (size_t)j * 3072 * 1024, M, DIFF_N, D, D}; pg8::StaticOrder S; S.init(M, DIFF_N, G, (int)blockIdx.x);
                pg8::EpiBf16 E{Hb, DIFF_N};
                REPS(1) PH_GEMMB pg8::gemm_phase<pg8::EpiBf16, pg8::StaticOrder, true, true, D, D>(lds, g, S, E); }
            xcd_barrier(xbar);
#ifndef NO_PREP
            diff_prep_phase(Hb, p.positions, (bf16_t*)(ws + WS_VT), lds);
#endif
            xcd_barrier(xbar);
#ifndef NO_ATT
            REPS(3) diff_attn_phase(Hb, (const bf16_t*)(ws + WS_VT), (bf16_t*)(ws + WS_O), p.in[9] + j * 64, p.in[10] + j * 64, p.in[11] + j * 64, p.in[12] + j * 64, p.in[13] + j * 128, lambda_init, lds);
#endif
            xcd_barrier(xbar);
            {   pg8::Gemm g{(const bf16_t*)(ws + WS_O), (const bf16_t*)(wsw + W_DWOUT) + (size_t)j * 1024 * 1024, M, D, D, D}; pg8::StaticOrder S; S.init(M, D, G, (int)blockIdx.x);
                pg8::EpiResid E{resid, p.out, D, ALPHA};
                PH_GEMMR pg8::gemm_phase<pg8::EpiResid, pg8::StaticOrder, true, true, D, D>(lds, g, S, E); }
        }
        xcd_barrier(xbar);
#ifndef NO_LN
        ln_phase(p.out, XN, p.in[19] + layer * D, p.in[20] + layer * D);
#endif
        xcd_barrier(xbar);
        {
            bf16_t* ACT = (bf16_t*)(ws + WS_ACT); float* HALO = (float*)(ws + WS_HALO); float* HALO2 = (float*)(ws + WS_HALO2);
            const float* fcw = p.in[16] + (size_t)layer * 3 * FFN_N; const float* fcb = p.in[17] + (size_t)layer * FFN_N;
            {   pg8::Gemm g{XN, (const bf16_t*)(wsw + W_FUP) + (size_t)layer * 5632 * 1024, M, FFN_N, D, D}; pg8::StaticOrder S; S.init(M, FFN_N, G, (int)blockIdx.x);
                pg8::EpiFfnAct E{ACT, fcw, fcb, HALO, HALO2, (LAS float*)(lds + 131072 + 2048)};
                pg8::gemm_phase<pg8::EpiFfnAct, pg8::StaticOrder, true, true, D, D>(lds, g, S, E); }
            xcd_barrier(xbar);
            ffn_fixup_phase(ACT, HALO, HALO2, fcw, fcb);
            xcd_barrier(xbar);
            {   pg8::Gemm g{ACT, (const bf16_t*)(wsw + W_FDOWN) + (size_t)layer * 1024 * 2816, M, D, FFN_H, FFN_H}; pg8::StaticOrder S; S.init(M, D, G, (int)blockIdx.x);
                pg8::EpiResid E{p.out, p.out, D, ALPHA};
                pg8::gemm_phase<pg8::EpiResid, pg8::StaticOrder, true, true, FFN_H, FFN_H>(lds, g, S, E); }
        }
        xcd_barrier(xbar);
#ifndef NO_LN
        ln_phase(p.out, XN, p.in[21] + layer * D, p.in[22] + layer * D);
        if (PROBE_REP == 5) { for (int e_ = 0; e_ < 12; ++e_) xcd_barrier(xbar); }
#endif
        xcd_barrier(xbar);
    }
}
}

extern "C" void kernel_launch(void* const* d_in, const int* in_sizes, int n_in, void* d_out, int out_size, void* d_ws, size_t ws_size, hipStream_t stream) {
    static int grid = 0;
    if (grid == 0) {
        if (n_in != 23 || ws_size < mk::WS_END) { fprintf(stderr, "kernel_launch: unexpected n_in %d / ws_size %zu (need %zu)\n", n_in, ws_size, (size_t)mk::WS_END); grid = -1; return; }
        int dev = 0, cus = 0, per_cu = 0;
        hipGetDevice(&dev); hipDeviceGetAttribute(&cus, hipDeviceAttributeMultiprocessorCount, dev);
        if (hipFuncSetAttribute((const void*)mk::fwd_megakernel, hipFuncAttributeMaxDynamicSharedMemorySize, mk::LDS_BYTES) != hipSuccess) { fprintf(stderr, "kernel_launch: hipFuncSetAttribute failed\n"); grid = -1; return; }
        if (hipOccupancyMaxActiveBlocksPerMultiprocessor(&per_cu, (const void*)mk::fwd_megakernel, mk::NTHR, mk::LDS_BYTES) != hipSuccess || per_cu < 1) { fprintf(stderr, "kernel_launch: occupancy query gave %d\n", per_cu); per_cu = 1; }
        (void)hipGetLastError();
        grid = cus * per_cu;
        fprintf(stderr, "kernel_launch: grid %d (cus %d x %d)\n", grid, cus, per_cu);
    }
    if (grid < 0) return;
    mk::Params p{};
    for (int i = 0; i < 23; ++i) p.in[i] = (const float*)d_in[i];
    p.positions = (const int*)d_in[1]; p.out = (float*)d_out; p.ws = (unsigned char*)d_ws;
    if (hipMemsetAsync(d_ws, 0, 16384, stream) != hipSuccess) { fprintf(stderr, "kernel_launch: memset failed\n"); return; }
    void* args[] = {&p};
    hipError_t e = hipLaunchCooperativeKernel((const void*)mk::fwd_megakernel, dim3(grid), dim3(mk::NTHR), args, mk::LDS_BYTES, stream);
    if (e != hipSuccess) fprintf(stderr, "cooperative launch failed: %s (grid %d)\n", hipGetErrorString(e), grid);
}
```

Measured before the change: 12.74 ms.

## Fuse residual LayerNorm into GEMM epilogue with cross-block row-stat exchange

Adds an epilogue for the output and down-projection GEMMs that computes the residual sum, accumulates per-row sum and sum-of-squares, and exchanges partial stats across the four column tiles of a row block through global memory with a counter-based spin wait. It then normalizes in registers and writes both the fp32 output and the bf16 normalized copy. This removes the separate LayerNorm phase and one grid barrier per sublayer, but it relies on all tiles of a row block being co-resident, so it is enabled only when the grid is 256. Smaller changes ride along: a lazy rescale in the softmax that skips the running-max correction when no lane's max grows, fast rcp and exp2 intrinsics, and wave and lane IDs passed as scalars.

```diff
diff --git a/kernel.hip b/kernel.hip
--- a/kernel.hip
+++ b/kernel.hip
@@ -71,13 +71,80 @@
     }
 };
 
+struct EpiResidLn {
+    static constexpr bool PERM = false, AFTER_DRAIN = false;
+    const float* base; float* out; bf16_t* xn; const float* g; const float* b; float alpha, eps;
+    unsigned* xbuf;
+    unsigned* cnt;
+    PG8_LAS float* sl;
+    __device__ __forceinline__ void operator()(f32x4 (&acc)[2][2][4][2], const Unit& u, int wr, int wc, int fr_, int fq_) const {
+        typedef unsigned u32x2 __attribute__((ext_vector_type(2)));
+        int fr = fr_, fq = fq_; asm volatile("" : "+v"(fr), "+v"(fq));
+        const int col0 = u.pn * BM + wc * 32 + 4 * fq;
+        const int lane = fq * 16 + fr, wid = wr * 4 + wc, tid = wid * 64 + lane;
+#pragma unroll
+        for (int ai = 0; ai < 2; ++ai)
+#pragma unroll
+            for (int m = 0; m < 4; ++m) { const int r = ai * HALF + wr * 64 + m * 16 + fr; const size_t off = (size_t)(u.pm * BM + r) * 1024 + col0;
+                float s = 0.f, q = 0.f;
+#pragma unroll
+                for (int bj = 0; bj < 2; ++bj)
+#pragma unroll
+                    for (int n = 0; n < 2; ++n) { const f32x4 bs = *(const f32x4*)(base + off + bj * HALF + n * 16); const f32x4 y = bs * alpha + acc[ai][bj][m][n]; acc[ai][bj][m][n] = y;
+                        s += (y[0] + y[1]) + (y[2] + y[3]); q += (y[0] * y[0] + y[1] * y[1]) + (y[2] * y[2] + y[3] * y[3]); }
+                s += __shfl_xor(s, 16); s += __shfl_xor(s, 32); q += __shfl_xor(q, 16); q += __shfl_xor(q, 32);
+                if (fq == 0) { sl[(r * 4 + wc) * 2] = s; sl[(r * 4 + wc) * 2 + 1] = q; }
+                asm volatile("" ::: "memory"); }
+        asm volatile("s_waitcnt lgkmcnt(0)" ::: "memory"); __builtin_amdgcn_s_barrier(); asm volatile("" ::: "memory");
+        if (tid < 256) {
+            const PG8_LAS f32x4* pp = (const PG8_LAS f32x4*)(sl + tid * 8); const f32x4 p0 = pp[0], p1 = pp[1];
+            const float S = (p0[0] + p0[2]) + (p1[0] + p1[2]), Q = (p0[1] + p0[3]) + (p1[1] + p1[3]);
+            unsigned* xp = xbuf + (((size_t)u.pm * 4 + u.pn) * 256 + tid) * 2;
+            __hip_atomic_store(xp, __float_as_uint(S), __ATOMIC_RELAXED, __HIP_MEMORY_SCOPE_AGENT); __hip_atomic_store(xp + 1, __float_as_uint(Q), __ATOMIC_RELAXED, __HIP_MEMORY_SCOPE_AGENT);
+            asm volatile("s_waitcnt vmcnt(0)" ::: "memory");
+            if (lane == 0) __hip_atomic_fetch_add(cnt + 16 * u.pm, 1u, __ATOMIC_RELAXED, __HIP_MEMORY_SCOPE_AGENT);
+        }
+        if (wid == 0) {
+            unsigned sp = 0;
+            while ((unsigned)__builtin_amdgcn_readfirstlane(__hip_atomic_load(cnt + 16 * u.pm, __ATOMIC_RELAXED, __HIP_MEMORY_SCOPE_AGENT)) < 16u) { __builtin_amdgcn_s_sleep(2); if (++sp > (1u << 22)) break; }
+            __builtin_amdgcn_fence(__ATOMIC_ACQUIRE, "agent");
+        }
+        asm volatile("s_waitcnt vmcnt(0) lgkmcnt(0)" ::: "memory"); __builtin_amdgcn_s_barrier(); asm volatile("" ::: "memory");
+        if (tid < 256) {
+            float S = 0.f, Q = 0.f;
+#pragma unroll
+            for (int t = 0; t < 4; ++t) { unsigned* xp = xbuf + (((size_t)u.pm * 4 + t) * 256 + tid) * 2;
+                S += __uint_as_float(__hip_atomic_load(xp, __ATOMIC_RELAXED, __HIP_MEMORY_SCOPE_AGENT)); Q += __uint_as_float(__hip_atomic_load(xp + 1, __ATOMIC_RELAXED, __HIP_MEMORY_SCOPE_AGENT)); }
+            const float mean = S * (1.f / 1024.f), var = fmaxf(Q * (1.f / 1024.f) - mean * mean, 0.f);
+            sl[2048 + tid * 2] = mean; sl[2048 + tid * 2 + 1] = 1.f / sqrtf(var + eps);
+        }
+        asm volatile("s_waitcnt lgkmcnt(0)" ::: "memory"); __builtin_amdgcn_s_barrier(); asm volatile("" ::: "memory");
+#pragma unroll
+        for (int bj = 0; bj < 2; ++bj)
+#pragma unroll
+            for (int n = 0; n < 2; ++n) {
+                const f32x4 gv = *(const f32x4*)(g + col0 + bj * HALF + n * 16), bv = *(const f32x4*)(b + col0 + bj * HALF + n * 16);
+#pragma unroll
+                for (int ai = 0; ai < 2; ++ai)
+#pragma unroll
+                    for (int m = 0; m < 4; ++m) { const int r = ai * HALF + wr * 64 + m * 16 + fr; const size_t off = (size_t)(u.pm * BM + r) * 1024 + col0 + bj * HALF + n * 16;
+                        const float mean = sl[2048 + r * 2], rstd = sl[2048 + r * 2 + 1];
+                        const f32x4 o = (acc[ai][bj][m][n] - mean) * rstd * gv + bv;
+                        *(f32x4*)(out + off) = o;
+                        u32x2 w; w.x = cvt_pk_bf16(o[0], o[1]); w.y = cvt_pk_bf16(o[2], o[3]); *(u32x2*)(xn + off) = w; }
+                asm volatile("" ::: "memory");
+            }
+    }
+};
+
 __device__ __forceinline__ float dpp_ror1(float v) { float r; asm volatile("s_nop 1\n\tv_mov_b32_dpp %0, %1 row_ror:1 row_mask:0xf bank_mask:0xf" : "=&v"(r) : "v"(v)); return r; }
 __device__ __forceinline__ float dpp_ror2(float v) { float r; asm volatile("s_nop 1\n\tv_mov_b32_dpp %0, %1 row_ror:2 row_mask:0xf bank_mask:0xf" : "=&v"(r) : "v"(v)); return r; }
-__device__ __forceinline__ float silu_f(float x) { return x / (1.f + __expf(-x)); }
+__device__ __forceinline__ float silu_f(float x) { return x * __builtin_amdgcn_rcpf(1.f + __expf(-x)); }
 struct EpiFfnAct {
     static constexpr bool PERM = true, AFTER_DRAIN = false;
     bf16_t* ACT; const float* cw; const float* cb; float* HALO; float* HALO2; PG8_LAS float* hl;
-    __device__ __forceinline__ void operator()(const f32x4 (&acc)[2][2][4][2], const Unit& u, int wr, int wc, int fr, int fq) const {
+    __device__ __forceinline__ void operator()(const f32x4 (&acc)[2][2][4][2], const Unit& u, int wr, int wc, int fr_, int fq_) const {
+        int fr = fr_, fq = fq_; asm volatile("" : "+v"(fr), "+v"(fq));
         const int cc0 = wc * 32 + 8 * fq, colA = u.pn * 128 + cc0;
         if (fr >= 14) {
 #pragma unroll
@@ -136,9 +203,10 @@
 };
 
 template <class Epi, class Sched, bool ALIGN_EPI, bool SP2, int KC, int LDAC>
-__device__ __forceinline__ void gemm_phase(PG8_LAS unsigned char* lds, const Gemm g, const Sched& S, const Epi& E) {
-    int tid_ = threadIdx.x; asm volatile("" : "+v"(tid_));
-    const int tid = tid_, wid = __builtin_amdgcn_readfirstlane(tid >> 6), lane = tid & 63, wr = wid >> 2, wc = wid & 3, fr = lane & 15, fq = lane >> 4;
+__device__ __forceinline__ void gemm_phase(int widk, PG8_LAS unsigned char* lds, const Gemm g, const Sched& S, const Epi& E) {
+    int lane_; asm volatile("v_mbcnt_lo_u32_b32 %0, -1, 0\n\tv_mbcnt_hi_u32_b32 %0, -1, %0" : "=v"(lane_));
+    int wid_ = widk; asm volatile("" : "+s"(wid_));
+    const int wid = wid_, lane = lane_, tid = wid * 64 + lane, wr = wid >> 2, wc = wid & 3, fr = lane & 15, fq = lane >> 4;
     constexpr int K = KC, nt = K / BK;
     unsigned voffA[2], voffB[2];
 #pragma unroll
@@ -290,6 +358,9 @@
 constexpr size_t W_GWIN = 0, W_GWAB = W_GWIN + 2ull * 4096 * 1024 * 2, W_GWOUT = W_GWAB + 2ull * 16 * 1024 * 2, W_DWIN = W_GWOUT + 2ull * 1024 * 1024 * 2,
                  W_DWOUT = W_DWIN + 2ull * 3072 * 1024 * 2, W_FUP = W_DWOUT + 2ull * 1024 * 1024 * 2, W_FDOWN = W_FUP + 4ull * 5632 * 1024 * 2, W_END = W_FDOWN + 4ull * 1024 * 2816 * 2;
 static_assert(WS_W + W_END <= 106 * MiB, "weights region");
+constexpr size_t WS_CNT = 16384;
+constexpr size_t WS_CTL_BYTES = 16384 + 8 * 256 * 16 * 4;
+constexpr size_t WS_XBUF = 1 * MiB;
 constexpr size_t WS_GB = 106 * MiB;
 constexpr size_t WS_XN = 112 * MiB;
 constexpr size_t WS_H = 240 * MiB;
@@ -302,7 +373,7 @@
 constexpr size_t WS_O = WS_VT + 128 * MiB;
 constexpr size_t WS_END = WS_WN + 128 * MiB;
 static_assert(WS_END <= 1024 * MiB, "workspace map");
-constexpr int LDS_BYTES = 131072 + 2048 + 8192;
+constexpr int LDS_BYTES = 131072 + 2048 + 10240;
 
 __device__ __forceinline__ float bf2f(unsigned short h) { return __uint_as_float((unsigned)h << 16); }
 __device__ __forceinline__ unsigned short f2bf(float f) { return (unsigned short)(cvt_pk_bf16(f, 0.f) & 0xffffu); }
@@ -311,7 +382,7 @@
     for (int o = 1; o < 64; o <<= 1) v += __shfl_xor(v, o);
     return v;
 }
-__device__ __forceinline__ float silu(float x) { return x / (1.f + __expf(-x)); }
+__device__ __forceinline__ float silu(float x) { return x * __builtin_amdgcn_rcpf(1.f + __expf(-x)); }
 __device__ __forceinline__ void unpack8(const u32x4 v, float (&o)[8]) {
     o[0] = __uint_as_float(v.x << 16); o[1] = __uint_as_float(v.x & 0xffff0000u); o[2] = __uint_as_float(v.y << 16); o[3] = __uint_as_float(v.y & 0xffff0000u);
     o[4] = __uint_as_float(v.z << 16); o[5] = __uint_as_float(v.z & 0xffff0000u); o[6] = __uint_as_float(v.w << 16); o[7] = __uint_as_float(v.w & 0xffff0000u);
@@ -319,8 +390,9 @@
 __device__ __forceinline__ u32x4 pack8(const float (&o)[8]) { u32x4 w; w.x = cvt_pk_bf16(o[0], o[1]); w.y = cvt_pk_bf16(o[2], o[3]); w.z = cvt_pk_bf16(o[4], o[5]); w.w = cvt_pk_bf16(o[6], o[7]); return w; }
 __device__ __forceinline__ int crow(int r, int hi) { return (r & 3) + 8 * (r >> 2) + 4 * hi; }
 #define LDS_WAIT() asm volatile("s_waitcnt lgkmcnt(0)" ::: "memory")
-#define MK_IDS() int tid_ = threadIdx.x; asm volatile("" : "+v"(tid_));   \
-    const int tid = tid_, lane = tid & 63, wid = __builtin_amdgcn_readfirstlane(tid >> 6); const int G_ = gridDim.x, gw = blockIdx.x * NWAVES + wid, NGW = G_ * NWAVES, gt = blockIdx.x * NTHR + tid, NGT = G_ * NTHR; \
+#define MK_IDS() int lane_; asm volatile("v_mbcnt_lo_u32_b32 %0, -1, 0\n\tv_mbcnt_hi_u32_b32 %0, -1, %0" : "=v"(lane_));   \
+      \
+    int wid_ = widk; asm volatile("" : "+s"(wid_)); const int lane = lane_, wid = wid_, tid = wid * 64 + lane; const int G_ = gridDim.x, gw = blockIdx.x * NWAVES + wid, NGW = G_ * NWAVES, gt = blockIdx.x * NTHR + tid, NGT = G_ * NTHR; \
     (void)lane; (void)wid; (void)gw; (void)NGW; (void)gt; (void)NGT
 
 template <bool UPPERM = false> __device__ __forceinline__ void transpose_item(const float* W, int ldw, int K, int nblk, bf16_t* WT, LAS float* scr, int item, int lane) {
@@ -376,10 +448,11 @@
     nloc = mine > 0u ? mine : 1u; nx = cnt > 0u ? cnt : 1u;
 }
 
-__device__ __forceinline__ void xcd_barrier(const XcdBarrier& b) {
+__device__ __forceinline__ void xcd_barrier(const XcdBarrier& b, int widk) {
     asm volatile("s_waitcnt vmcnt(0)" ::: "memory");
     __syncthreads();
-    if (threadIdx.x == 0) {
+    int xl_; asm volatile("v_mbcnt_lo_u32_b32 %0, -1, 0\n\tv_mbcnt_hi_u32_b32 %0, -1, %0" : "=v"(xl_));
+    if (widk == 0 && xl_ == 0) {
         unsigned* bar = b.bar;
         __builtin_amdgcn_s_waitcnt(0);
         unsigned nloc = b.st[0], nx = b.st[1];
@@ -412,7 +485,7 @@
     unsigned char* ws;
 };
 
-__device__ __forceinline__ void prologue(const Params& p, LAS unsigned char* lds) {
+__device__ __forceinline__ void prologue(int widk, const Params& p, LAS unsigned char* lds) {
     MK_IDS(); const int wave = wid;
     LAS float* scr = (LAS float*)(lds + wave * 16384);
     unsigned char* wsw = p.ws + WS_W;
@@ -433,7 +506,7 @@
     for (int e = gt; e < M * D / 8; e += NGT) { const f32x4 a = x4[2 * e], b = x4[2 * e + 1]; u32x4 w; w.x = cvt_pk_bf16(a[0], a[1]); w.y = cvt_pk_bf16(a[2], a[3]); w.z = cvt_pk_bf16(b[0], b[1]); w.w = cvt_pk_bf16(b[2], b[3]); xn[e] = w; }
 }
 
-__device__ __forceinline__ void ln_phase(float* X, bf16_t* XN, const float* g, const float* b) {
+__device__ __forceinline__ void ln_phase(int widk, float* X, bf16_t* XN, const float* g, const float* b) {
     MK_IDS();
     f32x4 gv[4], bv[4];
 #pragma unroll
@@ -453,7 +526,7 @@
     }
 }
 
-__device__ __forceinline__ void ffn_fixup_phase(bf16_t* ACT, const float* HALO, const float* HALO2, const float* cw, const float* cb) {
+__device__ __forceinline__ void ffn_fixup_phase(int widk, bf16_t* ACT, const float* HALO, const float* HALO2, const float* cw, const float* cb) {
     MK_IDS();
     constexpr int NCG = FFN_H / 4;
     for (int item = gt; item < (M / 256) * NCG; item += NGT) {
@@ -477,7 +550,7 @@
     }
 }
 
-__device__ __forceinline__ void gdn_ab_phase(const bf16_t* XN, const bf16_t* wabT  , const float* a_log, const float* dt_bias, float* G, float* BETA) {
+__device__ __forceinline__ void gdn_ab_phase(int widk, const bf16_t* XN, const bf16_t* wabT  , const float* a_log, const float* dt_bias, float* G, float* BETA) {
     MK_IDS();
     const int n = lane & 15, q4 = lane >> 4, h = n & 7;
     const float al = -__expf(a_log[h]), db = dt_bias[h];
@@ -571,7 +644,7 @@
 #undef INV_ROW
 }
 
-__device__ __forceinline__ void gdn_phase_a(bf16_t* H, const float* G, const float* BETA, const float* convw  , bf16_t* TG, bf16_t* ATT, LAS unsigned char* lds) {
+__device__ __forceinline__ void gdn_phase_a(int widk, bf16_t* H, const float* G, const float* BETA, const float* convw  , bf16_t* TG, bf16_t* ATT, LAS unsigned char* lds) {
     MK_IDS();
     LAS float* gcs = (LAS float*)(lds + GA_GC); LAS float* bts = (LAS float*)(lds + GA_BT); LAS float* cwl = (LAS float*)(lds + GA_CW);
     for (int bh = blockIdx.x; bh < 256; bh += gridDim.x) {
@@ -636,7 +709,7 @@
     __syncthreads();
 }
 
-__device__ __forceinline__ void gdn_phase_b(bf16_t* H, const float* G, const float* BETA, const float* normw  , const bf16_t* TG, const bf16_t* ATT, LAS unsigned char* lds) {
+__device__ __forceinline__ void gdn_phase_b(int widk, bf16_t* H, const float* G, const float* BETA, const float* normw  , const bf16_t* TG, const bf16_t* ATT, LAS unsigned char* lds) {
     MK_IDS();
     LAS float* gcs = (LAS float*)(lds + GB_GC); LAS float* bts = (LAS float*)(lds + GB_BT);
     const int n16 = lane & 15, q4 = lane >> 4;
@@ -742,7 +815,7 @@
     }
 }
 
-__device__ __forceinline__ void diff_prep_phase(bf16_t* H  , const int* positions, bf16_t* VT  , LAS unsigned char* lds) {
+__device__ __forceinline__ void diff_prep_phase(int widk, bf16_t* H  , const int* positions, bf16_t* VT  , LAS unsigned char* lds) {
     MK_IDS();
     for (int item = gt; item < M * 4; item += NGT) {
         const int m = item >> 2, g4 = item & 3; const float pos = (float)positions[m];
@@ -778,7 +851,7 @@
 }
 
 constexpr int AT_STAGE = 36864, AT_K = 0, AT_V = 64 * 272;
-__device__ __forceinline__ void diff_attn_phase(const bf16_t* H, const bf16_t* VT, bf16_t* O, const float* lq1, const float* lk1, const float* lq2, const float* lk2, const float* subw, float lambda_init,
+__device__ __forceinline__ void diff_attn_phase(int widk, const bf16_t* H, const bf16_t* VT, bf16_t* O, const float* lq1, const float* lk1, const float* lq2, const float* lk2, const float* subw, float lambda_init,
                                                 LAS unsigned char* lds) {
     MK_IDS();
     const float lam = __expf(wave_sum(lq1[lane] * lk1[lane])) - __expf(wave_sum(lq2[lane] * lk2[lane])) + lambda_init;
@@ -831,15 +904,19 @@
 #pragma unroll
                         for (int r = 0; r < 16; ++r) mx = fmaxf(mx, p[kb][r]);
                     mx = fmaxf(mx, __shfl_xor(mx, 32));
-                    const float mnew = fmaxf(mrun, mx), al = exp2f(mrun - mnew); mrun = mnew;
+                    const float mnew = fmaxf(mrun, mx);
+                    if (__any(mnew > mrun)) {
+                        const float al = __builtin_amdgcn_exp2f(mrun - mnew); lrun *= al;
+#pragma unroll
+                        for (int d = 0; d < 4; ++d) o[d] = o[d] * al;
+                    }
+                    mrun = mnew;
                     float ls = 0.f;
 #pragma unroll
                     for (int kb = 0; kb < 2; ++kb)
 #pragma unroll
-                        for (int r = 0; r < 16; ++r) { p[kb][r] = exp2f(p[kb][r] - mnew); ls += p[kb][r]; }
-                    lrun = lrun * al + ls;
-#pragma unroll
-                    for (int d = 0; d < 4; ++d) o[d] = o[d] * al;
+                        for (int r = 0; r < 16; ++r) { p[kb][r] = __builtin_amdgcn_exp2f(p[kb][r] - mnew); ls += p[kb][r]; }
+                    lrun += ls;
 #pragma unroll
                     for (int kb = 0; kb < 2; ++kb)
 #pragma unroll
@@ -886,21 +963,23 @@
     }
 }
 
-__global__ void __launch_bounds__(NTHR, 2) fwd_megakernel(Params p) {
+template <bool FUSED_LN> __global__ void __launch_bounds__(NTHR, 2) fwd_megakernel(Params p) {
     extern __shared__ __attribute__((aligned(16))) unsigned char lds_raw[];
     LAS unsigned char* lds = (LAS unsigned char*)lds_raw;
     cg::grid_group grid = cg::this_grid();
+    const int widk = __builtin_amdgcn_readfirstlane((int)threadIdx.x >> 6);
     volatile LAS unsigned* bst = (volatile LAS unsigned*)(lds + 131072 + 1024);
     if (threadIdx.x < 2) bst[threadIdx.x] = 0u;
     __syncthreads();
     const XcdBarrier xbar = xcd_barrier_post((unsigned*)p.ws, bst);
     const int G = gridDim.x;
+    constexpr bool fused_ln = FUSED_LN;
     unsigned char* ws = p.ws; unsigned char* wsw = ws + WS_W;
     bf16_t* XN = (bf16_t*)(ws + WS_XN); bf16_t* Hb = (bf16_t*)(ws + WS_H);
     float* Gb = (float*)(ws + WS_GB); float* BETAb = Gb + (size_t)M * 8;
 
 #ifndef NO_PRO
-    REPS(4) prologue(p, lds);
+    REPS(4) prologue(widk, p, lds);
 #endif
     grid.sync();
     for (int layer = 0; layer < DEPTH; ++layer) {
@@ -909,64 +988,63 @@
         if ((layer & 1) == 0) {
             {   pg8::Gemm g{XN, (const bf16_t*)(wsw + W_GWIN) + (size_t)j * 4096 * 1024, M, GDN_NMAIN, D, D}; pg8::StaticOrder S; S.init(M, GDN_NMAIN, G, (int)blockIdx.x);
                 pg8::EpiBf16 E{Hb, GDN_NMAIN};
-                REPS(1) PH_GEMMB pg8::gemm_phase<pg8::EpiBf16, pg8::StaticOrder, true, true, D, D>(lds, g, S, E); }
+                REPS(1) PH_GEMMB pg8::gemm_phase<pg8::EpiBf16, pg8::StaticOrder, true, true, D, D>(widk, lds, g, S, E); }
 #ifndef NO_AB
-            REPS(4) gdn_ab_phase(XN, (const bf16_t*)(wsw + W_GWAB) + (size_t)j * 16 * 1024, p.in[4] + j * 8, p.in[5] + j * 8, Gb, BETAb);
+            REPS(4) gdn_ab_phase(widk, XN, (const bf16_t*)(wsw + W_GWAB) + (size_t)j * 16 * 1024, p.in[4] + j * 8, p.in[5] + j * 8, Gb, BETAb);
 #endif
-            xcd_barrier(xbar);
+            xcd_barrier(xbar, widk);
 #ifndef NO_GA
-            gdn_phase_a(Hb, Gb, BETAb, p.in[3] + (size_t)j * 4 * 3072, (bf16_t*)(ws + WS_XN) + (size_t)32 * 1024 * 1024, (bf16_t*)(ws + WS_XN), lds);
+            gdn_phase_a(widk, Hb, Gb, BETAb, p.in[3] + (size_t)j * 4 * 3072, (bf16_t*)(ws + WS_XN) + (size_t)32 * 1024 * 1024, (bf16_t*)(ws + WS_XN), lds);
 #endif
-            xcd_barrier(xbar);
+            xcd_barrier(xbar, widk);
 #ifndef NO_GB
-            gdn_phase_b(Hb, Gb, BETAb, p.in[6] + j * 128, (const bf16_t*)(ws + WS_XN) + (size_t)32 * 1024 * 1024, (const bf16_t*)(ws + WS_XN), lds);
+            gdn_phase_b(widk, Hb, Gb, BETAb, p.in[6] + j * 128, (const bf16_t*)(ws + WS_XN) + (size_t)32 * 1024 * 1024, (const bf16_t*)(ws + WS_XN), lds);
 #endif
-            xcd_barrier(xbar);
+            xcd_barrier(xbar, widk);
             {   pg8::Gemm g{Hb + 2048, (const bf16_t*)(wsw + W_GWOUT) + (size_t)j * 1024 * 1024, M, D, D, GDN_NMAIN}; pg8::StaticOrder S; S.init(M, D, G, (int)blockIdx.x);
-                pg8::EpiResid E{resid, p.out, D, ALPHA};
-                PH_GEMMR pg8::gemm_phase<pg8::EpiResid, pg8::StaticOrder, true, true, D, GDN_NMAIN>(lds, g, S, E); }
+                if constexpr (fused_ln) { pg8::EpiResidLn E{resid, p.out, XN, p.in[19] + layer * D, p.in[20] + layer * D, ALPHA, LN_EPS, (unsigned*)(ws + WS_XBUF), (unsigned*)(ws + WS_CNT) + (size_t)(2 * layer) * 4096, (LAS float*)(lds + 131072 + 2048)};
+                    pg8::gemm_phase<pg8::EpiResidLn, pg8::StaticOrder, true, true, D, GDN_NMAIN>(widk, lds, g, S, E); }
+                else { pg8::EpiResid E{resid, p.out, D, ALPHA};
+                    PH_GEMMR pg8::gemm_phase<pg8::EpiResid, pg8::StaticOrder, true, true, D, GDN_NMAIN>(widk, lds, g, S, E); } }
         } else {
             const float lambda_init = 0.8f - 0.6f * expf(-0.3f * (float)layer);
             {   pg8::Gemm g{XN, (const bf16_t*)(wsw + W_DWIN) + (size_t)j * 3072 * 1024, M, DIFF_N, D, D}; pg8::StaticOrder S; S.init(M, DIFF_N, G, (int)blockIdx.x);
                 pg8::EpiBf16 E{Hb, DIFF_N};
-                REPS(1) PH_GEMMB pg8::gemm_phase<pg8::EpiBf16, pg8::StaticOrder, true, true, D, D>(lds, g, S, E); }
-            xcd_barrier(xbar);
+                REPS(1) PH_GEMMB pg8::gemm_phase<pg8::EpiBf16, pg8::StaticOrder, true, true, D, D>(widk, lds, g, S, E); }
+            xcd_barrier(xbar, widk);
 #ifndef NO_PREP
-            diff_prep_phase(Hb, p.positions, (bf16_t*)(ws + WS_VT), lds);
+            diff_prep_phase(widk, Hb, p.positions, (bf16_t*)(ws + WS_VT), lds);
 #endif
-            xcd_barrier(xbar);
+            xcd_barrier(xbar, widk);
 #ifndef NO_ATT
-            REPS(3) diff_attn_phase(Hb, (const bf16_t*)(ws + WS_VT), (bf16_t*)(ws + WS_O), p.in[9] + j * 64, p.in[10] + j * 64, p.in[11] + j * 64, p.in[12] + j * 64, p.in[13] + j * 128, lambda_init, lds);
+            REPS(3) diff_attn_phase(widk, Hb, (const bf16_t*)(ws + WS_VT), (bf16_t*)(ws + WS_O), p.in[9] + j * 64, p.in[10] + j * 64, p.in[11] + j * 64, p.in[12] + j * 64, p.in[13] + j * 128, lambda_init, lds);
 #endif
-            xcd_barrier(xbar);
+            xcd_barrier(xbar, widk);
             {   pg8::Gemm g{(const bf16_t*)(ws + WS_O), (const bf16_t*)(wsw + W_DWOUT) + (size_t)j * 1024 * 1024, M, D, D, D}; pg8::StaticOrder S; S.init(M, D, G, (int)blockIdx.x);
-                pg8::EpiResid E{resid, p.out, D, ALPHA};
-                PH_GEMMR pg8::gemm_phase<pg8::EpiResid, pg8::StaticOrder, true, true, D, D>(lds, g, S, E); }
-        }
-        xcd_barrier(xbar);
-#ifndef NO_LN
-        ln_phase(p.out, XN, p.in[19] + layer * D, p.in[20] + layer * D);
-#endif
-        xcd_barrier(xbar);
+                if constexpr (fused_ln) { pg8::EpiResidLn E{resid, p.out, XN, p.in[19] + layer * D, p.in[20] + layer * D, ALPHA, LN_EPS, (unsigned*)(ws + WS_XBUF), (unsigned*)(ws + WS_CNT) + (size_t)(2 * layer) * 4096, (LAS float*)(lds + 131072 + 2048)};
+                    pg8::gemm_phase<pg8::EpiResidLn, pg8::StaticOrder, true, true, D, D>(widk, lds, g, S, E); }
+                else { pg8::EpiResid E{resid, p.out, D, ALPHA};
+                    PH_GEMMR pg8::gemm_phase<pg8::EpiResid, pg8::StaticOrder, true, true, D, D>(widk, lds, g, S, E); } }
+        }
+        xcd_barrier(xbar, widk);
+        if constexpr (!fused_ln) { ln_phase(widk, p.out, XN, p.in[19] + layer * D, p.in[20] + layer * D); xcd_barrier(xbar, widk); }
         {
             bf16_t* ACT = (bf16_t*)(ws + WS_ACT); float* HALO = (float*)(ws + WS_HALO); float* HALO2 = (float*)(ws + WS_HALO2);
             const float* fcw = p.in[16] + (size_t)layer * 3 * FFN_N; const float* fcb = p.in[17] + (size_t)layer * FFN_N;
             {   pg8::Gemm g{XN, (const bf16_t*)(wsw + W_FUP) + (size_t)layer * 5632 * 1024, M, FFN_N, D, D}; pg8::StaticOrder S; S.init(M, FFN_N, G, (int)blockIdx.x);
                 pg8::EpiFfnAct E{ACT, fcw, fcb, HALO, HALO2, (LAS float*)(lds + 131072 + 2048)};
-                pg8::gemm_phase<pg8::EpiFfnAct, pg8::StaticOrder, true, true, D, D>(lds, g, S, E); }
-            xcd_barrier(xbar);
-            ffn_fixup_phase(ACT, HALO, HALO2, fcw, fcb);
-            xcd_barrier(xbar);
+                pg8::gemm_phase<pg8::EpiFfnAct, pg8::StaticOrder, true, true, D, D>(widk, lds, g, S, E); }
+            xcd_barrier(xbar, widk);
+            ffn_fixup_phase(widk, ACT, HALO, HALO2, fcw, fcb);
+            xcd_barrier(xbar, widk);
             {   pg8::Gemm g{ACT, (const bf16_t*)(wsw + W_FDOWN) + (size_t)layer * 1024 * 2816, M, D, FFN_H, FFN_H}; pg8::StaticOrder S; S.init(M, D, G, (int)blockIdx.x);
-                pg8::EpiResid E{p.out, p.out, D, ALPHA};
-                pg8::gemm_phase<pg8::EpiResid, pg8::StaticOrder, true, true, FFN_H, FFN_H>(lds, g, S, E); }
-        }
-        xcd_barrier(xbar);
-#ifndef NO_LN
-        ln_phase(p.out, XN, p.in[21] + layer * D, p.in[22] + layer * D);
-        if (PROBE_REP == 5) { for (int e_ = 0; e_ < 12; ++e_) xcd_barrier(xbar); }
-#endif
-        xcd_barrier(xbar);
+                if constexpr (fused_ln) { pg8::EpiResidLn E{p.out, p.out, XN, p.in[21] + layer * D, p.in[22] + layer * D, ALPHA, LN_EPS, (unsigned*)(ws + WS_XBUF), (unsigned*)(ws + WS_CNT) + (size_t)(2 * layer + 1) * 4096, (LAS float*)(lds + 131072 + 2048)};
+                    pg8::gemm_phase<pg8::EpiResidLn, pg8::StaticOrder, true, true, FFN_H, FFN_H>(widk, lds, g, S, E); }
+                else { pg8::EpiResid E{p.out, p.out, D, ALPHA};
+                    pg8::gemm_phase<pg8::EpiResid, pg8::StaticOrder, true, true, FFN_H, FFN_H>(widk, lds, g, S, E); } }
+        }
+        xcd_barrier(xbar, widk);
+        if constexpr (!fused_ln) { ln_phase(widk, p.out, XN, p.in[21] + layer * D, p.in[22] + layer * D); xcd_barrier(xbar, widk); }
     }
 }
 }
@@ -976,9 +1054,10 @@
     if (grid == 0) {
         if (n_in != 23 || ws_size < mk::WS_END) { fprintf(stderr, "kernel_launch: unexpected n_in %d / ws_size %zu (need %zu)\n", n_in, ws_size, (size_t)mk::WS_END); grid = -1; return; }
         int dev = 0, cus = 0, per_cu = 0;
-        hipGetDevice(&dev); hipDeviceGetAttribute(&cus, hipDeviceAttributeMultiprocessorCount, dev);
-        if (hipFuncSetAttribute((const void*)mk::fwd_megakernel, hipFuncAttributeMaxDynamicSharedMemorySize, mk::LDS_BYTES) != hipSuccess) { fprintf(stderr, "kernel_launch: hipFuncSetAttribute failed\n"); grid = -1; return; }
-        if (hipOccupancyMaxActiveBlocksPerMultiprocessor(&per_cu, (const void*)mk::fwd_megakernel, mk::NTHR, mk::LDS_BYTES) != hipSuccess || per_cu < 1) { fprintf(stderr, "kernel_launch: occupancy query gave %d\n", per_cu); per_cu = 1; }
+        (void)hipGetDevice(&dev); (void)hipDeviceGetAttribute(&cus, hipDeviceAttributeMultiprocessorCount, dev);
+        const void* kfn = (const void*)mk::fwd_megakernel<true>; const void* kfn2 = (const void*)mk::fwd_megakernel<false>;
+        if (hipFuncSetAttribute(kfn, hipFuncAttributeMaxDynamicSharedMemorySize, mk::LDS_BYTES) != hipSuccess || hipFuncSetAttribute(kfn2, hipFuncAttributeMaxDynamicSharedMemorySize, mk::LDS_BYTES) != hipSuccess) { fprintf(stderr, "kernel_launch: hipFuncSetAttribute failed\n"); grid = -1; return; }
+        if (hipOccupancyMaxActiveBlocksPerMultiprocessor(&per_cu, kfn, mk::NTHR, mk::LDS_BYTES) != hipSuccess || per_cu < 1) { fprintf(stderr, "kernel_launch: occupancy query gave %d\n", per_cu); per_cu = 1; }
         (void)hipGetLastError();
         grid = cus * per_cu;
         fprintf(stderr, "kernel_launch: grid %d (cus %d x %d)\n", grid, cus, per_cu);
@@ -987,8 +1066,8 @@
     mk::Params p{};
     for (int i = 0; i < 23; ++i) p.in[i] = (const float*)d_in[i];
     p.positions = (const int*)d_in[1]; p.out = (float*)d_out; p.ws = (unsigned char*)d_ws;
-    if (hipMemsetAsync(d_ws, 0, 16384, stream) != hipSuccess) { fprintf(stderr, "kernel_launch: memset failed\n"); return; }
+    if (hipMemsetAsync(d_ws, 0, mk::WS_CTL_BYTES, stream) != hipSuccess) { fprintf(stderr, "kernel_launch: memset failed\n"); return; }
     void* args[] = {&p};
-    hipError_t e = hipLaunchCooperativeKernel((const void*)mk::fwd_megakernel, dim3(grid), dim3(mk::NTHR), args, mk::LDS_BYTES, stream);
+    hipError_t e = hipLaunchCooperativeKernel(grid == 256 ? (const void*)mk::fwd_megakernel<true> : (const void*)mk::fwd_megakernel<false>, dim3(grid), dim3(mk::NTHR), args, mk::LDS_BYTES, stream);
     if (e != hipSuccess) fprintf(stderr, "cooperative launch failed: %s (grid %d)\n", hipGetErrorString(e), grid);
 }
```

After: 11.95 ms. 1.07x faster.
